# Optimization experiments

Measured on AMD Instinct MI355X. Metric: run time of the kernel, lower is better.

## Reference

```python
import jax, jax.numpy as jnp
from jax import lax
import numpy as np


D_MODEL = 1024
BATCH = 16
SEQ = 2048
DEPTH = 4

GRID_W = 64
CTX_LEN = 256
N_MIXERS = 4
EPS = 1e-6
ROPE_THETA = 10000.0
NEG_INF = -1e30
Q_BLOCK = 128
HEAD_DIM = 64
D_FF = -(-(8 * D_MODEL) // (3 * 256)) * 256
SWA_HEADS = D_MODEL // HEAD_DIM
SWA_KV_HEADS = 4
SWA_WINDOW = 128
NA_HEADS = D_MODEL // HEAD_DIM
NA_KH = 8
NA_KW = 16
NA_QCB = 16
NA_SLAB = 2 * NA_KW
POOL_WINDOWS = (2, 4, 8, 16)
POOL_GROUPS = len(POOL_WINDOWS)
POOL_DG = D_MODEL // POOL_GROUPS
MLA_HEADS = 16
MLA_NOPE = 64
MLA_ROPE = 32
MLA_V = 64
MLA_Q_RANK = 256
MLA_KV_RANK = 128


def n_layers_of(m):
    return len(range(m, DEPTH, N_MIXERS))


def rms_norm(x, g):
    xf = x.astype(jnp.float32)
    y = xf * lax.rsqrt(jnp.mean(xf * xf, axis=-1, keepdims=True) + EPS)
    return (y * g.astype(jnp.float32)).astype(x.dtype)


def modulate(x, g, shift, scale):
    return rms_norm(x, g) * (1 + scale) + shift


def rope_1d(x, pos):
    half = x.shape[-1] // 2
    freqs = ROPE_THETA ** (-jnp.arange(half, dtype=jnp.float32) / half)
    ang = pos.astype(jnp.float32)[:, None] * freqs[None, :]
    cos = jnp.cos(ang)[:, None, :]
    sin = jnp.sin(ang)[:, None, :]
    xf = x.astype(jnp.float32)
    x1, x2 = xf[..., :half], xf[..., half:]
    return jnp.concatenate([x1 * cos - x2 * sin, x1 * sin + x2 * cos], -1).astype(x.dtype)


def rope_2d_axial(x, length):
    t = jnp.arange(length)
    d = x.shape[-1] // 2
    return jnp.concatenate([rope_1d(x[..., :d], t // GRID_W), rope_1d(x[..., d:], t % GRID_W)], -1)


def softmax_f32(s, sink=None):
    if sink is None:
        return jax.nn.softmax(s, axis=-1)
    sink = jnp.broadcast_to(sink, s.shape[:-1] + (1,))
    return jax.nn.softmax(jnp.concatenate([s, sink], -1), axis=-1)[..., :-1]


def swiglu(h, w_gu, w_down):
    gu = h @ w_gu
    return (jax.nn.silu(gu[..., :D_FF]) * gu[..., D_FF:]) @ w_down


def swa_mixer(a_lat, a_ctx, w_qkv, g_q, g_k, sink, w_o, need_ctx):
    B, L, _ = a_lat.shape
    Lc = a_ctx.shape[1]
    Hq, Hk, dh = SWA_HEADS, SWA_KV_HEADS, HEAD_DIM
    G = Hq // Hk
    nq, nk = Hq * dh, Hk * dh
    scale = dh ** -0.5
    qkv = a_lat @ w_qkv
    q = rope_2d_axial(rms_norm(qkv[..., :nq].reshape(B, L, Hq, dh), g_q), L)
    k = rope_2d_axial(rms_norm(qkv[..., nq:nq + nk].reshape(B, L, Hk, dh), g_k), L)
    v = qkv[..., nq + nk:].reshape(B, L, Hk, dh)
    kv_c = a_ctx @ w_qkv[:, nq:]
    k_c = rms_norm(kv_c[..., :nk].reshape(B, Lc, Hk, dh), g_k)
    v_c = kv_c[..., nk:].reshape(B, Lc, Hk, dh)
    sink_g = sink.astype(jnp.float32).reshape(Hk, G)[None, :, :, None, None]
    nb = L // Q_BLOCK
    span = Q_BLOCK + 2 * SWA_WINDOW
    pad = ((0, 0), (SWA_WINDOW, SWA_WINDOW), (0, 0), (0, 0))
    k_p = jnp.pad(k, pad)
    v_p = jnp.pad(v, pad)
    q_blocks = jnp.moveaxis(q.reshape(B, nb, Q_BLOCK, Hk, G, dh), 1, 0)
    ctx_valid = jnp.ones((Q_BLOCK, Lc), bool)

    def block(args):
        b, q_b = args
        start = b * Q_BLOCK
        k_b = jnp.concatenate([lax.dynamic_slice_in_dim(k_p, start, span, 1), k_c], 1)
        v_b = jnp.concatenate([lax.dynamic_slice_in_dim(v_p, start, span, 1), v_c], 1)
        q_pos = start + jnp.arange(Q_BLOCK)
        k_pos = start - SWA_WINDOW + jnp.arange(span)
        valid = (jnp.abs(q_pos[:, None] - k_pos[None, :]) <= SWA_WINDOW) & (k_pos >= 0) & (k_pos < L)
        valid = jnp.concatenate([valid, ctx_valid], 1)
        s = jnp.einsum('bqhgd,bkhd->bhgqk', q_b, k_b, preferred_element_type=jnp.float32) * scale
        p = softmax_f32(jnp.where(valid, s, NEG_INF), sink_g).astype(v_b.dtype)
        return jnp.einsum('bhgqk,bkhd->bqhgd', p, v_b)

    o = lax.map(block, (jnp.arange(nb), q_blocks))
    y_lat = jnp.moveaxis(o, 0, 1).reshape(B, L, nq) @ w_o
    y_ctx = None
    if need_ctx:
        q_c = rms_norm((a_ctx @ w_qkv[:, :nq]).reshape(B, Lc, Hk, G, dh), g_q)
        s = jnp.einsum('bqhgd,bkhd->bhgqk', q_c, k_c, preferred_element_type=jnp.float32) * scale
        p = softmax_f32(s, sink_g).astype(v_c.dtype)
        y_ctx = jnp.einsum('bhgqk,bkhd->bqhgd', p, v_c).reshape(B, Lc, nq) @ w_o
    return y_lat, y_ctx


def na_mixer(a_lat, a_ctx, w_qkv, g_q, g_k, rpb, w_o, need_ctx):
    B, L, _ = a_lat.shape
    Lc = a_ctx.shape[1]
    H, dh = NA_HEADS, HEAD_DIM
    n = H * dh
    scale = dh ** -0.5
    rows = L // GRID_W
    kh = min(NA_KH, rows)
    qkv = a_lat @ w_qkv
    q = rms_norm(qkv[..., :n].reshape(B, rows, GRID_W, H, dh), g_q)
    k = rms_norm(qkv[..., n:2 * n].reshape(B, rows, GRID_W, H, dh), g_k)
    v = qkv[..., 2 * n:].reshape(B, rows, GRID_W, H, dh)
    kv_c = a_ctx @ w_qkv[:, n:]
    k_c = rms_norm(kv_c[..., :n].reshape(B, Lc, H, dh), g_k)
    v_c = kv_c[..., n:].reshape(B, Lc, H, dh)
    ncb = GRID_W // NA_QCB
    q_col = np.arange(GRID_W).reshape(ncb, NA_QCB)
    slab0 = [int(s) for s in np.clip(np.arange(ncb) * NA_QCB - NA_KW // 2, 0, GRID_W - NA_SLAB)]
    col_start = np.clip(q_col - NA_KW // 2, 0, GRID_W - NA_KW)
    key_col = np.asarray(slab0)[:, None] + np.arange(NA_SLAB)
    kc3 = key_col[:, None, :]
    col_valid = (kc3 >= col_start[..., None]) & (kc3 < col_start[..., None] + NA_KW)
    dc_idx = (np.clip(kc3 - q_col[..., None], -(NA_KW - 1), NA_KW - 1) + NA_KW - 1)[:, :, None, :]
    nkey = kh * NA_SLAB
    valid_lat = np.broadcast_to(col_valid[:, :, None, :], (ncb, NA_QCB, kh, NA_SLAB)).reshape(ncb, NA_QCB, nkey)
    valid = jnp.asarray(np.concatenate([valid_lat, np.ones((ncb, NA_QCB, Lc), bool)], -1))
    rpb_f = rpb.astype(jnp.float32)

    def slabs(t):
        return jnp.stack([t[:, :, s:s + NA_SLAB] for s in slab0], 1).reshape(B, ncb, nkey, H, dh)

    def row_step(args):
        r, q_r = args
        r0 = jnp.clip(r - kh // 2, 0, rows - kh)
        k_s = slabs(lax.dynamic_slice_in_dim(k, r0, kh, 1))
        v_s = slabs(lax.dynamic_slice_in_dim(v, r0, kh, 1))
        dr_idx = (r0 + jnp.arange(kh) - r + NA_KH - 1)[None, None, :, None]
        bias = rpb_f[:, dr_idx, dc_idx].reshape(H, ncb, NA_QCB, nkey)
        q_b = q_r.reshape(B, ncb, NA_QCB, H, dh)
        s_lat = jnp.einsum('bjqhd,bjkhd->bhjqk', q_b, k_s, preferred_element_type=jnp.float32) * scale + bias
        s_ctx = jnp.einsum('bjqhd,bkhd->bhjqk', q_b, k_c, preferred_element_type=jnp.float32) * scale
        p = softmax_f32(jnp.where(valid, jnp.concatenate([s_lat, s_ctx], -1), NEG_INF)).astype(v.dtype)
        o = (jnp.einsum('bhjqk,bjkhd->bjqhd', p[..., :nkey], v_s)
             + jnp.einsum('bhjqk,bkhd->bjqhd', p[..., nkey:], v_c))
        return o.reshape(B, GRID_W, H, dh)

    o = lax.map(row_step, (jnp.arange(rows), jnp.moveaxis(q, 1, 0)))
    y_lat = jnp.moveaxis(o, 0, 1).reshape(B, L, n) @ w_o
    y_ctx = None
    if need_ctx:
        q_c = rms_norm((a_ctx @ w_qkv[:, :n]).reshape(B, Lc, H, dh), g_q)
        s = jnp.einsum('bqhd,bkhd->bhqk', q_c, k_c, preferred_element_type=jnp.float32) * scale
        p = softmax_f32(s).astype(v_c.dtype)
        y_ctx = jnp.einsum('bhqk,bkhd->bqhd', p, v_c).reshape(B, Lc, n) @ w_o
    return y_lat, y_ctx


def multi_pool(h):
    B, L, _ = h.shape
    hf = h.astype(jnp.float32)
    cs = jnp.pad(lax.cumsum(hf, axis=1), ((0, 0), (1, 0), (0, 0)))
    t = jnp.arange(L)
    outs = []
    for g, w in enumerate(POOL_WINDOWS):
        lo = jnp.clip(t - w // 2, 0, L)
        hi = jnp.clip(t - w // 2 + w, 0, L)
        cg = cs[..., g * POOL_DG:(g + 1) * POOL_DG]
        outs.append((cg[:, hi] - cg[:, lo]) / (hi - lo).astype(jnp.float32)[None, :, None])
    return (jnp.concatenate(outs, -1) - hf).astype(h.dtype)


def pool_mixer(a_lat, a_ctx, w, b, scale, need_ctx):
    def mix(h):
        B, L, _ = h.shape
        p = multi_pool(h).reshape(B, L, POOL_GROUPS, POOL_DG)
        y = jnp.einsum('blgc,gcd->blgd', p, w) + b
        return y.reshape(B, L, D_MODEL) * scale
    return mix(a_lat), (mix(a_ctx) if need_ctx else None)


def mla_mixer(a_lat, a_ctx, w_a, g_cq, g_ckv, w_uq, w_ukv, g_q, g_k, w_o, need_ctx):
    H, dn, dr, dv = MLA_HEADS, MLA_NOPE, MLA_ROPE, MLA_V
    dqk = dn + dr
    qr = MLA_Q_RANK
    scale = dqk ** -0.5

    def queries(cq_raw):
        B_, L_, _ = cq_raw.shape
        c_q = rms_norm(cq_raw, g_cq)
        return rms_norm((c_q @ w_uq).reshape(B_, L_, H, dqk), g_q)

    def keys_values(kv_raw):
        B_, L_, _ = kv_raw.shape
        c_kv = rms_norm(kv_raw[..., :MLA_KV_RANK], g_ckv)
        k_r = jnp.broadcast_to(kv_raw[..., MLA_KV_RANK:][:, :, None, :], (B_, L_, H, dr))
        kv = (c_kv @ w_ukv).reshape(B_, L_, H, dn + dv)
        k = rms_norm(jnp.concatenate([kv[..., :dn], k_r], -1), g_k)
        return k, kv[..., dn:]

    def rope_part(t):
        return jnp.concatenate([t[..., :dn], rope_2d_axial(t[..., dn:], t.shape[1])], -1)

    B, L, _ = a_lat.shape
    Lc = a_ctx.shape[1]
    proj = a_lat @ w_a
    q = rope_part(queries(proj[..., :qr]))
    k, v = keys_values(proj[..., qr:])
    k = rope_part(k)
    if need_ctx:
        proj_c = a_ctx @ w_a
        q_c = queries(proj_c[..., :qr])
        kv_raw_c = proj_c[..., qr:]
    else:
        kv_raw_c = a_ctx @ w_a[:, qr:]
    k_c, v_c = keys_values(kv_raw_c)
    k_all = jnp.concatenate([k, k_c], 1)
    v_all = jnp.concatenate([v, v_c], 1)
    nb = L // Q_BLOCK
    q_blocks = jnp.moveaxis(q.reshape(B, nb, Q_BLOCK, H, dqk), 1, 0)

    def block(q_b):
        s = jnp.einsum('bqhd,bkhd->bhqk', q_b, k_all, preferred_element_type=jnp.float32) * scale
        p = softmax_f32(s).astype(v_all.dtype)
        return jnp.einsum('bhqk,bkhd->bqhd', p, v_all)

    o = lax.map(block, q_blocks)
    y_lat = jnp.moveaxis(o, 0, 1).reshape(B, L, H * dv) @ w_o
    y_ctx = None
    if need_ctx:
        s = jnp.einsum('bqhd,bkhd->bhqk', q_c, k_c, preferred_element_type=jnp.float32) * scale
        p = softmax_f32(s).astype(v_c.dtype)
        y_ctx = jnp.einsum('bhqk,bkhd->bqhd', p, v_c).reshape(B, Lc, H * dv) @ w_o
    return y_lat, y_ctx


def setup_inputs(seed: int = 0) -> dict:
    key = jax.random.key(seed)
    ks = iter(jax.random.split(key, 48))
    f32 = jnp.float32

    def nrm(shape, fan_in, gain=1.0):
        return jax.random.normal(next(ks), shape, f32) * (gain * fan_in ** -0.5)

    def gains(shape):
        return 1.0 + 0.05 * jax.random.normal(next(ks), shape, f32)

    def small(shape, s=0.01):
        return s * jax.random.normal(next(ks), shape, f32)

    D = D_MODEL
    nA, nB, nC, nD = (n_layers_of(m) for m in range(N_MIXERS))
    dqk = MLA_NOPE + MLA_ROPE
    return {
        'x': jax.random.normal(next(ks), (BATCH, SEQ, D), f32),
        'c': jax.random.normal(next(ks), (BATCH, D), f32),
        'ctx': jax.random.normal(next(ks), (BATCH, CTX_LEN, D), f32),
        'c_ctx': jax.random.normal(next(ks), (D,), f32),
        'w_ada': nrm((DEPTH, D, 6 * D), D, 0.5),
        'b_ada': small((DEPTH, 6 * D)),
        'g_mix': gains((DEPTH, D)),
        'g_ffn': gains((DEPTH, D)),
        'w_gate_up': nrm((DEPTH, D, 2 * D_FF), D),
        'w_down': nrm((DEPTH, D_FF, D), D_FF),
        'swa_w_qkv': nrm((nA, D, (SWA_HEADS + 2 * SWA_KV_HEADS) * HEAD_DIM), D),
        'swa_g_q': gains((nA, HEAD_DIM)),
        'swa_g_k': gains((nA, HEAD_DIM)),
        'swa_sink': small((nA, SWA_HEADS), 0.5),
        'swa_w_o': nrm((nA, SWA_HEADS * HEAD_DIM, D), SWA_HEADS * HEAD_DIM),
        'na_w_qkv': nrm((nB, D, 3 * NA_HEADS * HEAD_DIM), D),
        'na_g_q': gains((nB, HEAD_DIM)),
        'na_g_k': gains((nB, HEAD_DIM)),
        'na_rpb': small((nB, NA_HEADS, 2 * NA_KH - 1, 2 * NA_KW - 1), 0.1),
        'na_w_o': nrm((nB, NA_HEADS * HEAD_DIM, D), NA_HEADS * HEAD_DIM),
        'pool_w': nrm((nC, POOL_GROUPS, POOL_DG, POOL_DG), POOL_DG),
        'pool_b': small((nC, POOL_GROUPS, POOL_DG)),
        'pool_scale': gains((nC, D)),
        'mla_w_a': nrm((nD, D, MLA_Q_RANK + MLA_KV_RANK + MLA_ROPE), D),
        'mla_g_cq': gains((nD, MLA_Q_RANK)),
        'mla_g_ckv': gains((nD, MLA_KV_RANK)),
        'mla_w_uq': nrm((nD, MLA_Q_RANK, MLA_HEADS * dqk), MLA_Q_RANK),
        'mla_w_ukv': nrm((nD, MLA_KV_RANK, MLA_HEADS * (MLA_NOPE + MLA_V)), MLA_KV_RANK),
        'mla_g_q': gains((nD, dqk)),
        'mla_g_k': gains((nD, dqk)),
        'mla_w_o': nrm((nD, MLA_HEADS * MLA_V, D), MLA_HEADS * MLA_V),
    }


def reference(x, c, ctx, c_ctx, w_ada, b_ada, g_mix, g_ffn, w_gate_up, w_down,
              swa_w_qkv, swa_g_q, swa_g_k, swa_sink, swa_w_o,
              na_w_qkv, na_g_q, na_g_k, na_rpb, na_w_o,
              pool_w, pool_b, pool_scale,
              mla_w_a, mla_g_cq, mla_g_ckv, mla_w_uq, mla_w_ukv, mla_g_q, mla_g_k, mla_w_o):
    cond = jax.nn.silu(c)
    cond_c = jax.nn.silu(c_ctx)
    h, hc = x, ctx
    for i in range(DEPTH):
        m, j = i % N_MIXERS, i // N_MIXERS
        need_ctx = i < DEPTH - 1
        mod = (cond @ w_ada[i] + b_ada[i])[:, None, :]
        mod_c = cond_c @ w_ada[i] + b_ada[i]
        sh1, sc1, gt1, sh2, sc2, gt2 = jnp.split(mod, 6, axis=-1)
        sh1c, sc1c, gt1c, sh2c, sc2c, gt2c = jnp.split(mod_c, 6, axis=-1)
        a = modulate(h, g_mix[i], sh1, sc1)
        ac = modulate(hc, g_mix[i], sh1c, sc1c)
        if m == 0:
            y, yc = swa_mixer(a, ac, swa_w_qkv[j], swa_g_q[j], swa_g_k[j], swa_sink[j], swa_w_o[j], need_ctx)
        elif m == 1:
            y, yc = na_mixer(a, ac, na_w_qkv[j], na_g_q[j], na_g_k[j], na_rpb[j], na_w_o[j], need_ctx)
        elif m == 2:
            y, yc = pool_mixer(a, ac, pool_w[j], pool_b[j], pool_scale[j], need_ctx)
        else:
            y, yc = mla_mixer(a, ac, mla_w_a[j], mla_g_cq[j], mla_g_ckv[j], mla_w_uq[j], mla_w_ukv[j],
                              mla_g_q[j], mla_g_k[j], mla_w_o[j], need_ctx)
        h = h + gt1 * y
        h = h + gt2 * swiglu(modulate(h, g_ffn[i], sh2, sc2), w_gate_up[i], w_down[i])
        if need_ctx:
            hc = hc + gt1c * yc
            hc = hc + gt2c * swiglu(modulate(hc, g_ffn[i], sh2c, sc2c), w_gate_up[i], w_down[i])
    return h
```

## Files before the change

### kernel.hip

```cpp
#include <hip/hip_runtime.h>
#include <hip/hip_cooperative_groups.h>
#include <cstdio>
#include <cstdint>
#include <cmath>
namespace cg = cooperative_groups;

namespace pg8 {
#define PG8_LAS __attribute__((address_space(3)))
typedef unsigned short bf16_t;
typedef short bf16x8 __attribute__((ext_vector_type(8)));
typedef float f32x4 __attribute__((ext_vector_type(4)));
typedef unsigned u32x4 __attribute__((ext_vector_type(4)));
constexpr int BM = 256, BK = 64, HALF = 128, HTB = HALF * BK * 2  , STAGE_BYTES = 8 * HTB, NXCD = 8, WGM = 8;

__host__ __device__ __forceinline__ int lds_byte(int r, int c) { const int st = (r >> 4) * 2 + (c >> 5), rr = r & 15, cc = c & 31, ob = rr * 64 + cc * 2; return st * 1024 + (ob ^ (((ob >> 9) & 1) << 5)); }
__host__ __device__ __forceinline__ void stage_rc(int b, int& R, int& C) { const int st = b / 1024, sb = b % 1024, swz = sb ^ (((sb >> 9) & 1) << 5); R = (st >> 1) * 16 + swz / 64; C = (st & 1) * 32 + (swz % 64) / 2; }
__host__ __device__ __forceinline__ int perm32(int rho) { const int n = rho >> 4, i = rho & 15; return 8 * (i >> 2) + 4 * n + (i & 3); }

struct Unit { int pm, pn; };
struct Gemm { const bf16_t* A; const bf16_t* Bt; int M, N, K, lda, ldb, akoff; };

struct StaticOrder {
    int nM, nN, nwg, G, c;
    __host__ __device__ void init(int M, int N, int G_, int c_) { nM = M / BM; nN = N / BM; nwg = nM * nN; G = G_; c = c_; }
    __host__ __device__ bool next(int i, Unit& u) const {
        const long L = (long)i * G + c; if (L >= nwg) return false;
        int wgid = (int)L; { const int q = nwg / NXCD, r = nwg % NXCD, xcd = wgid % NXCD, off = wgid / NXCD; wgid = (xcd < r ? xcd * (q + 1) : r * (q + 1) + (xcd - r) * q) + off; }
        const int nig = WGM * nN, gid = wgid / nig, fm = gid * WGM, gsz = (nM - fm) < WGM ? (nM - fm) : WGM;
        u.pm = fm + ((wgid % nig) % gsz); u.pn = (wgid % nig) / gsz; return true;
    }
    __device__ __forceinline__ void a_ready(const Unit&) const {}
    __device__ __forceinline__ void done(const Unit&) const {}
};

__device__ __forceinline__ unsigned cvt_pk_bf16(float lo, float hi) { unsigned r; asm volatile("v_cvt_pk_bf16_f32 %0, %1, %2" : "=v"(r) : "v"(lo), "v"(hi)); return r; }

struct EpiStore {
    static constexpr bool PERM = true, AFTER_DRAIN = false;
    bf16_t* O; int ldc;
    __device__ __forceinline__ void operator()(const f32x4 (&acc)[2][2][4][2], const Unit& u, int wr, int wc, int fr, int fq) const {
        const int row0 = u.pm * BM + wr * 64 + fr, col0 = u.pn * BM + wc * 32 + 8 * fq;
#pragma unroll
        for (int ai = 0; ai < 2; ++ai)
#pragma unroll
            for (int m = 0; m < 4; ++m) { bf16_t* rowp = O + (size_t)(row0 + ai * HALF + m * 16) * ldc + col0;
#pragma unroll
                for (int bj = 0; bj < 2; ++bj) { const f32x4 v0 = acc[ai][bj][m][0], v1 = acc[ai][bj][m][1];
                    u32x4 w; w.x = cvt_pk_bf16(v0[0], v0[1]); w.y = cvt_pk_bf16(v0[2], v0[3]); w.z = cvt_pk_bf16(v1[0], v1[1]); w.w = cvt_pk_bf16(v1[2], v1[3]);
                    *(u32x4*)(rowp + bj * HALF) = w; } }
    }
};
__device__ __forceinline__ float silu_mul(float g, float u) { return g * u * __builtin_amdgcn_rcpf(1.0f + __builtin_amdgcn_exp2f(-1.4426950408889634f * g)); }
struct EpiSwiglu {
    static constexpr bool PERM = true, AFTER_DRAIN = false;
    bf16_t* O; int ldc;
    __device__ __forceinline__ void operator()(const f32x4 (&acc)[2][2][4][2], const Unit& u, int wr, int wc, int fr, int fq) const {
        const int row0 = u.pm * BM + wr * 64 + fr, col0 = u.pn * HALF + wc * 32 + 8 * fq;
#pragma unroll
        for (int ai = 0; ai < 2; ++ai)
#pragma unroll
            for (int m = 0; m < 4; ++m) { bf16_t* rowp = O + (size_t)(row0 + ai * HALF + m * 16) * ldc + col0;
                const f32x4 g0 = acc[ai][0][m][0], g1 = acc[ai][0][m][1], u0 = acc[ai][1][m][0], u1 = acc[ai][1][m][1];
                u32x4 w; w.x = cvt_pk_bf16(silu_mul(g0[0], u0[0]), silu_mul(g0[1], u0[1])); w.y = cvt_pk_bf16(silu_mul(g0[2], u0[2]), silu_mul(g0[3], u0[3]));
                w.z = cvt_pk_bf16(silu_mul(g1[0], u1[0]), silu_mul(g1[1], u1[1])); w.w = cvt_pk_bf16(silu_mul(g1[2], u1[2]), silu_mul(g1[3], u1[3]));
                *(u32x4*)rowp = w; }
    }
};
constexpr int EP_LAT = 32768, EP_SEQ = 2048, EP_D = 1024, EP_MODLD = 6144;
struct EpiArgs { const float* in[31]; float* out; unsigned char* ws; int ph_lo, ph_hi; };
struct EpiResid {
    static constexpr bool PERM = false, AFTER_DRAIN = false;
    int first;
    int gate_off;
    int pool;
    unsigned mod_byte, hc_byte;
    __device__ __forceinline__ void operator()(const f32x4 (&acc)[2][2][4][2], const Unit& u, int wr, int wc, int fr, int fq) const {
        const __attribute__((address_space(4))) EpiArgs* a = (const __attribute__((address_space(4))) EpiArgs*)__builtin_amdgcn_kernarg_segment_ptr(); asm volatile("" : "+s"(a));
        unsigned char* ws = a->ws; float* HCp = (float*)(ws + hc_byte);
        const float* in_lat = first ? a->in[0] : a->out; const float* in_ctx = first ? a->in[2] : HCp; float* out_lat = a->out; float* out_ctx = HCp;
        const float* gate = (const float*)(ws + mod_byte) + gate_off; const float* bias = pool ? a->in[21] : nullptr; const float* cscale = pool ? a->in[22] : nullptr;
        const int rt = u.pm * BM; const bool isl = rt < EP_LAT; const int b = isl ? rt / EP_SEQ : 16;
        const float* ip = isl ? in_lat : in_ctx - (size_t)EP_LAT * EP_D; float* op = isl ? out_lat : out_ctx - (size_t)EP_LAT * EP_D;
        const int col0 = u.pn * BM + wc * 32 + 4 * fq; const float* gp = gate + (size_t)b * EP_MODLD + col0;
        f32x4 gv[2][2], bv[2][2], sv[2][2];
#pragma unroll
        for (int bj = 0; bj < 2; ++bj)
#pragma unroll
            for (int n = 0; n < 2; ++n) { gv[bj][n] = *(const f32x4*)(gp + bj * HALF + n * 16);
                bv[bj][n] = bias ? *(const f32x4*)(bias + col0 + bj * HALF + n * 16) : (f32x4){0.f, 0.f, 0.f, 0.f};
                sv[bj][n] = cscale ? *(const f32x4*)(cscale + col0 + bj * HALF + n * 16) : (f32x4){1.f, 1.f, 1.f, 1.f}; }
#pragma unroll
        for (int ai = 0; ai < 2; ++ai)
#pragma unroll
            for (int m = 0; m < 4; ++m) { const size_t off = (size_t)(rt + ai * HALF + wr * 64 + m * 16 + fr) * EP_D + col0;
#pragma unroll
                for (int bj = 0; bj < 2; ++bj)
#pragma unroll
                    for (int n = 0; n < 2; ++n) { const f32x4 bs = *(const f32x4*)(ip + off + bj * HALF + n * 16);
                        *(f32x4*)(op + off + bj * HALF + n * 16) = bs + gv[bj][n] * ((acc[ai][bj][m][n] + bv[bj][n]) * sv[bj][n]); } }
    }
};

template <class Epi, class Sched, bool ALIGN_EPI = false, bool SP2 = false>
__device__ __forceinline__ void gemm_phase(PG8_LAS unsigned char* lds, const Gemm g, const Sched& S, const Epi& E) {
    int tid_ = threadIdx.x; asm volatile("" : "+v"(tid_));
    const int tid = tid_, wid = __builtin_amdgcn_readfirstlane(tid >> 6), lane = tid & 63, wr = wid >> 2, wc = wid & 3, fr = lane & 15, fq = lane >> 4;
    const int K = g.K, nt = K / BK;
    unsigned voffA[2], voffB[2];
#pragma unroll
    for (int i = 0; i < 2; ++i) { int R, C; stage_rc(tid * 16 + i * 8192, R, C); const int Rb = Epi::PERM ? ((R & ~31) + perm32(R & 31)) : R;
        voffA[i] = (unsigned)(R * g.lda + C) * 2u; voffB[i] = (unsigned)(Rb * g.ldb + C) * 2u; }
    const size_t kstep = (size_t)(BK * 2);
    const size_t hstepA = (size_t)HALF * g.lda * 2, hstepB = (size_t)HALF * g.ldb * 2;
    const size_t tstepA = 2 * hstepA, tstepB = 2 * hstepB; const size_t akoff = (size_t)g.akoff * 2;
    const unsigned ldsw = (unsigned)wid * 1024u;
    const int aoff = lds_byte(wr * 64 + fr, fq * 8), boff = lds_byte(wc * 32 + fr, fq * 8);
#define PG8_SA(b, h) (((b) * 2 + (h)) * HTB)
#define PG8_SB(b, h) ((4 + (b) * 2 + (h)) * HTB)
#define PG8_STAGE(bufoff, gbase, voff) do { _Pragma("unroll") for (int _i = 0; _i < 2; ++_i) \
        __builtin_amdgcn_global_load_lds((const unsigned*)((const char*)(gbase) + (voff)[_i]), (PG8_LAS unsigned*)(lds + (bufoff) + ldsw + _i * 8192), 16, 0, 0); } while (0)
#define PG8_LDA(dst, b, h) do { _Pragma("unroll") for (int m = 0; m < 4; ++m) _Pragma("unroll") for (int k = 0; k < 2; ++k) dst[m][k] = *(const PG8_LAS bf16x8*)(lds + PG8_SA(b, h) + aoff + m * 2048 + k * 1024); } while (0)
#define PG8_LDB(dst, b, h) do { _Pragma("unroll") for (int n = 0; n < 2; ++n) _Pragma("unroll") for (int k = 0; k < 2; ++k) dst[n][k] = *(const PG8_LAS bf16x8*)(lds + PG8_SB(b, h) + boff + n * 2048 + k * 1024); } while (0)
#define PG8_MMA(ai, bj, At, Bt) do { __builtin_amdgcn_s_setprio(1); _Pragma("unroll") for (int m = 0; m < 4; ++m) _Pragma("unroll") for (int n = 0; n < 2; ++n) _Pragma("unroll") for (int k = 0; k < 2; ++k) \
        acc[ai][bj][m][n] = __builtin_amdgcn_mfma_f32_16x16x32_bf16(Bt[n][k], At[m][k], acc[ai][bj][m][n], 0, 0, 0); __builtin_amdgcn_s_setprio(0); } while (0)
#define PG8_WAIT_V(n) asm volatile("s_waitcnt vmcnt(" #n ")" ::: "memory")
#define PG8_WAIT_L(n) asm volatile("s_waitcnt lgkmcnt(" #n ")" ::: "memory")
#define PG8_BAR __builtin_amdgcn_s_barrier()
#define PG8_SCHED __builtin_amdgcn_sched_barrier(0)
    Unit cur, nxt; int ui = 0;
    if (!S.next(0, cur)) return;
    f32x4 acc[2][2][4][2];
#pragma unroll
    for (int a = 0; a < 2; ++a)
#pragma unroll
        for (int b = 0; b < 2; ++b)
#pragma unroll
            for (int m = 0; m < 4; ++m)
#pragma unroll
                for (int n = 0; n < 2; ++n) acc[a][b][m][n] = (f32x4){0.f, 0.f, 0.f, 0.f};
    bf16x8 At[4][2], B0[2][2], B1[2][2];
    const char* cA = (const char*)g.A + (size_t)cur.pm * tstepA + (size_t)cur.pn * akoff; const char* cB = (const char*)g.Bt + (size_t)cur.pn * tstepB;
    S.a_ready(cur);
    if constexpr (SP2) {
        PG8_STAGE(PG8_SB(0, 0), cB, voffB); PG8_STAGE(PG8_SB(0, 1), cB + hstepB, voffB); PG8_STAGE(PG8_SA(0, 0), cA, voffA); PG8_STAGE(PG8_SA(0, 1), cA + hstepA, voffA);
        if (wr == 1) PG8_BAR;
        PG8_WAIT_V(2); PG8_BAR;
        PG8_STAGE(PG8_SB(1, 0), cB + kstep, voffB); PG8_STAGE(PG8_SA(1, 0), cA + kstep, voffA); PG8_STAGE(PG8_SB(1, 1), cB + hstepB + kstep, voffB);
        PG8_WAIT_V(6); PG8_BAR;
    } else {
        PG8_STAGE(PG8_SB(0, 0), cB, voffB); PG8_STAGE(PG8_SA(0, 0), cA, voffA); PG8_STAGE(PG8_SB(0, 1), cB + hstepB, voffB); PG8_STAGE(PG8_SA(0, 1), cA + hstepA, voffA);
        if (wr == 1) PG8_BAR;
        PG8_WAIT_V(4); PG8_BAR;
        PG8_STAGE(PG8_SB(1, 0), cB + kstep, voffB); PG8_STAGE(PG8_SA(1, 0), cA + kstep, voffA); PG8_STAGE(PG8_SB(1, 1), cB + hstepB + kstep, voffB);
        PG8_WAIT_V(6); PG8_BAR;
    }
    for (;;) {
        const bool has_next = S.next(ui + 1, nxt);
        const char* nA = has_next ? (const char*)g.A + (size_t)nxt.pm * tstepA + (size_t)nxt.pn * akoff : cA; const char* nB = has_next ? (const char*)g.Bt + (size_t)nxt.pn * tstepB : cB;
        for (int t = 0; t < nt; t += 2) {
            const bool last = (t == nt - 2);
            const char* a1 = cA + (size_t)(t + 1) * kstep;
            const char* a2 = last ? nA : cA + (size_t)(t + 2) * kstep; const char* b2 = last ? nB : cB + (size_t)(t + 2) * kstep;
            const char* a3 = a2 + kstep; const char* b3 = b2 + kstep;
            if (last && has_next) S.a_ready(nxt);
            if constexpr (SP2) {
            PG8_LDB(B0, 0, 0); PG8_LDB(B1, 0, 1); PG8_SCHED; PG8_LDA(At, 0, 0); PG8_STAGE(PG8_SA(1, 1), a1 + hstepA, voffA);
            PG8_WAIT_V(8); PG8_WAIT_L(0); PG8_BAR; PG8_MMA(0, 0, At, B0); PG8_MMA(0, 1, At, B1); PG8_BAR; PG8_SCHED;
            PG8_LDA(At, 0, 1); PG8_STAGE(PG8_SB(0, 0), b2, voffB); PG8_STAGE(PG8_SB(0, 1), b2 + hstepB, voffB); PG8_STAGE(PG8_SA(0, 0), a2, voffA);
            PG8_WAIT_V(8); PG8_WAIT_L(0); PG8_BAR; PG8_MMA(1, 0, At, B0); PG8_MMA(1, 1, At, B1); PG8_BAR; PG8_SCHED;
            PG8_LDB(B0, 1, 0); PG8_LDB(B1, 1, 1); PG8_SCHED; PG8_LDA(At, 1, 0); PG8_STAGE(PG8_SA(0, 1), a2 + hstepA, voffA);
            PG8_WAIT_V(8); PG8_WAIT_L(0); PG8_BAR; PG8_MMA(0, 0, At, B0); PG8_MMA(0, 1, At, B1); PG8_BAR; PG8_SCHED;
            PG8_LDA(At, 1, 1); PG8_STAGE(PG8_SB(1, 0), b3, voffB); PG8_STAGE(PG8_SB(1, 1), b3 + hstepB, voffB); PG8_STAGE(PG8_SA(1, 0), a3, voffA);
            PG8_WAIT_V(8); PG8_WAIT_L(0); PG8_BAR; PG8_MMA(1, 0, At, B0); PG8_MMA(1, 1, At, B1); PG8_BAR; PG8_SCHED;
            } else {
            PG8_LDB(B0, 0, 0); PG8_SCHED; PG8_LDA(At, 0, 0); PG8_STAGE(PG8_SA(1, 1), a1 + hstepA, voffA);
            PG8_WAIT_L(8); PG8_BAR; PG8_WAIT_L(0); PG8_MMA(0, 0, At, B0); PG8_BAR; PG8_SCHED;
            PG8_LDB(B1, 0, 1); PG8_STAGE(PG8_SB(0, 0), b2, voffB);
            PG8_BAR; PG8_WAIT_L(0); PG8_MMA(0, 1, At, B1); PG8_BAR;
            PG8_LDA(At, 0, 1); PG8_STAGE(PG8_SA(0, 0), a2, voffA);
            PG8_BAR; PG8_WAIT_L(0); PG8_MMA(1, 0, At, B0); PG8_BAR; PG8_SCHED;
            PG8_STAGE(PG8_SB(0, 1), b2 + hstepB, voffB);
            PG8_WAIT_V(6); PG8_BAR; PG8_MMA(1, 1, At, B1); PG8_BAR;
            PG8_LDB(B0, 1, 0); PG8_SCHED; PG8_LDA(At, 1, 0); PG8_STAGE(PG8_SA(0, 1), a2 + hstepA, voffA);
            PG8_WAIT_L(8); PG8_BAR; PG8_WAIT_L(0); PG8_MMA(0, 0, At, B0); PG8_BAR; PG8_SCHED;
            PG8_LDB(B1, 1, 1); PG8_STAGE(PG8_SB(1, 0), b3, voffB);
            PG8_BAR; PG8_WAIT_L(0); PG8_MMA(0, 1, At, B1); PG8_BAR;
            PG8_LDA(At, 1, 1); PG8_STAGE(PG8_SA(1, 0), a3, voffA);
            PG8_BAR; PG8_WAIT_L(0); PG8_MMA(1, 0, At, B0); PG8_BAR; PG8_SCHED;
            PG8_STAGE(PG8_SB(1, 1), b3 + hstepB, voffB);
            PG8_WAIT_V(6); PG8_BAR; PG8_MMA(1, 1, At, B1); PG8_BAR;
            }
        }
        if constexpr (ALIGN_EPI) { if (wr == 0) PG8_BAR; }
        if constexpr (!Epi::AFTER_DRAIN) { E(acc, cur, wr, wc, fr, fq); S.done(cur); }
        if (!has_next) break;
#pragma unroll
        for (int a = 0; a < 2; ++a)
#pragma unroll
            for (int b = 0; b < 2; ++b)
#pragma unroll
                for (int m = 0; m < 4; ++m)
#pragma unroll
                    for (int n = 0; n < 2; ++n) acc[a][b][m][n] = (f32x4){0.f, 0.f, 0.f, 0.f};
        cur = nxt; cA = nA; cB = nB; ++ui;
        if constexpr (ALIGN_EPI) { if (wr == 1) PG8_BAR; }
    }
    PG8_WAIT_V(0);
    if constexpr (!ALIGN_EPI) { if (wr == 0) PG8_BAR; }
    PG8_BAR;
    if constexpr (Epi::AFTER_DRAIN) { E.fused(acc, cur, wr, wc, fr, fq, lds, wid, lane); S.done(cur); }
#undef PG8_SA
#undef PG8_SB
#undef PG8_STAGE
#undef PG8_LDA
#undef PG8_LDB
#undef PG8_MMA
#undef PG8_WAIT_V
#undef PG8_WAIT_L
#undef PG8_BAR
#undef PG8_SCHED
}
}

using pg8::bf16_t; using pg8::bf16x8; using pg8::f32x4; using pg8::u32x4;
typedef float f32x16 __attribute__((ext_vector_type(16)));
typedef unsigned u32x2 __attribute__((ext_vector_type(2)));
#define LAS __attribute__((address_space(3)))
constexpr int DM = 1024, NBATCH = 16, SEQ = 2048, LAT = NBATCH * SEQ, CTXL = 256, NCTX = NBATCH * CTXL, MTOT = LAT + NCTX, DFF = 2816, MODLD = 6 * DM, NMODB = 17;
constexpr float EPS = 1e-6f, LOG2E = 1.4426950408889634f;
constexpr int NTHREADS = 512, NWAVES = 8;
constexpr int LDS_BYTES = 139264;

constexpr size_t MiB = 1u << 20;
constexpr size_t WS_MOD = 0;
constexpr size_t WS_CTL = 1835008;
constexpr size_t WS_W = 2 * MiB;
constexpr size_t SZ_WGU = (size_t)2 * DFF * DM * 2, SZ_WDN = (size_t)DM * DFF * 2;
constexpr size_t WS_WGU = WS_W, WS_WDN = WS_WGU + 4 * SZ_WGU;
constexpr size_t WS_SWA_QKV = WS_WDN + 4 * SZ_WDN, WS_SWA_WO = WS_SWA_QKV + (size_t)1536 * DM * 2;
constexpr size_t WS_NA_QKV = WS_SWA_WO + (size_t)DM * DM * 2, WS_NA_WO = WS_NA_QKV + (size_t)3072 * DM * 2;
constexpr size_t WS_POOL = WS_NA_WO + (size_t)DM * DM * 2;
constexpr size_t WS_MLA_WA = WS_POOL + (size_t)DM * 256 * 2, WS_MLA_WUQ = WS_MLA_WA + (size_t)512 * DM * 2, WS_MLA_WUKV = WS_MLA_WUQ + (size_t)1536 * 256 * 2;
constexpr size_t WS_MLA_WO = WS_MLA_WUKV + (size_t)2048 * 128 * 2, WS_W_END = WS_MLA_WO + (size_t)DM * DM * 2;
constexpr size_t WS_HC = 86 * MiB;
constexpr size_t WS_RA = 102 * MiB;
constexpr size_t WS_RO = WS_RA + 72 * MiB;
constexpr size_t WS_RB = WS_RO + 72 * MiB;
constexpr size_t WS_END = 507 * MiB;
static_assert(WS_W_END <= WS_HC, "weights fit");
static_assert(WS_RB + (size_t)MTOT * 3072 * 2 <= WS_END && WS_RB + (size_t)MTOT * DFF * 2 <= WS_END, "big region");
constexpr size_t WS_PROJ = WS_RO, WS_QR = WS_PROJ + (size_t)MTOT * 512 * 2, WS_KV = WS_QR + (size_t)LAT * 1536 * 2, WS_KR = WS_KV + (size_t)MTOT * 2048 * 2;
static_assert(WS_KR + (size_t)MTOT * 512 * 2 <= WS_END, "mla region");

__device__ __forceinline__ unsigned f2bf(float f) { unsigned u = __builtin_bit_cast(unsigned, f); return (u + 0x7fffu + ((u >> 16) & 1u)) >> 16; }
__device__ __forceinline__ unsigned pk2(float lo, float hi) { return f2bf(lo) | (f2bf(hi) << 16); }
__device__ __forceinline__ float bflo(unsigned w) { return __builtin_bit_cast(float, w << 16); }
__device__ __forceinline__ float bfhi(unsigned w) { return __builtin_bit_cast(float, w & 0xffff0000u); }
__device__ __forceinline__ float wave_sum(float v) {
#pragma unroll
    for (int o = 1; o < 64; o <<= 1) v += __shfl_xor(v, o);
    return v;
}

struct Args { const float* in[31]; float* out; unsigned char* ws; int ph_lo, ph_hi; };
typedef const __attribute__((address_space(4))) Args* KArgs;

__device__ __forceinline__ void transpose_item(const float* W, int K, int N, bf16_t* WT, int drow0, int k0, int n0, LAS float* scr, int lane) {
#pragma unroll 8
    for (int i = 0; i < 32; ++i) { const int kk = 2 * i + (lane >> 5); scr[kk * 33 + (lane & 31)] = W[(size_t)(k0 + kk) * N + n0 + (lane & 31)]; }
    asm volatile("s_waitcnt lgkmcnt(0)" ::: "memory");
    const int c = lane & 7;
#pragma unroll
    for (int j = 0; j < 4; ++j) { const int n = (lane >> 3) + 8 * j; const LAS float* s = scr + (8 * c) * 33 + n;
        u32x4 o; o.x = pk2(s[0 * 33], s[1 * 33]); o.y = pk2(s[2 * 33], s[3 * 33]); o.z = pk2(s[4 * 33], s[5 * 33]); o.w = pk2(s[6 * 33], s[7 * 33]);
        *(u32x4*)(WT + (size_t)(drow0 + n) * K + k0 + 8 * c) = o; }
    asm volatile("s_waitcnt lgkmcnt(0)" ::: "memory");
}
__device__ __forceinline__ void transpose_job(const float* W, int K, int N, bf16_t* WT, int map, int item, LAS float* scr, int lane) {
    const int nblk = N / 32, kb = item / nblk, nb = item % nblk, k0 = 64 * kb, n0 = 32 * nb;
    int drow0 = n0;
    if (map == 1) { const bool up = n0 >= DFF; const int j = up ? n0 - DFF : n0; drow0 = (j >> 7) * 256 + (up ? 128 : 0) + (j & 127); }
    transpose_item(W, K, N, WT, drow0, k0, n0, scr, lane);
}
__device__ __forceinline__ void prologue_phase(const int TID, KArgs a, LAS unsigned char* lds) {
    const int tid = TID, lane = tid & 63, wave = tid >> 6;
    unsigned char* ws = a->ws;
    LAS float* scr = (LAS float*)(lds + wave * 16384);
    const int gw = blockIdx.x * NWAVES + wave, NGW = gridDim.x * NWAVES;
    constexpr int I_GU = (DM / 64) * (2 * DFF / 32), I_DN = (DFF / 64) * (DM / 32), I_SQ = (DM / 64) * (1536 / 32), I_SQ2 = (DM / 64) * (DM / 32), I_NQ = (DM / 64) * (3072 / 32);
    constexpr int I_PL = (256 / 64) * (256 / 32), I_WA = (DM / 64) * (416 / 32), I_UQ = (256 / 64) * (1536 / 32), I_UKV = (128 / 64) * (2048 / 32);
    constexpr int NITEMS = 4 * I_GU + 4 * I_DN + I_SQ + I_SQ2 + I_NQ + I_SQ2 + 4 * I_PL + I_WA + I_UQ + I_UKV + I_SQ2;
    for (int it = gw; it < NITEMS; it += NGW) {
        int r = it;
        if (r < 4 * I_GU) { const int l = r / I_GU; transpose_job(a->in[8] + (size_t)l * DM * 2 * DFF, DM, 2 * DFF, (bf16_t*)(ws + WS_WGU + l * SZ_WGU), 1, r % I_GU, scr, lane); continue; } r -= 4 * I_GU;
        if (r < 4 * I_DN) { const int l = r / I_DN; transpose_job(a->in[9] + (size_t)l * DFF * DM, DFF, DM, (bf16_t*)(ws + WS_WDN + l * SZ_WDN), 0, r % I_DN, scr, lane); continue; } r -= 4 * I_DN;
        if (r < I_SQ) { transpose_job(a->in[10], DM, 1536, (bf16_t*)(ws + WS_SWA_QKV), 0, r, scr, lane); continue; } r -= I_SQ;
        if (r < I_SQ2) { transpose_job(a->in[14], DM, DM, (bf16_t*)(ws + WS_SWA_WO), 0, r, scr, lane); continue; } r -= I_SQ2;
        if (r < I_NQ) { transpose_job(a->in[15], DM, 3072, (bf16_t*)(ws + WS_NA_QKV), 0, r, scr, lane); continue; } r -= I_NQ;
        if (r < I_SQ2) { transpose_job(a->in[19], DM, DM, (bf16_t*)(ws + WS_NA_WO), 0, r, scr, lane); continue; } r -= I_SQ2;
        if (r < 4 * I_PL) { const int g = r / I_PL; transpose_job(a->in[20] + (size_t)g * 65536, 256, 256, (bf16_t*)(ws + WS_POOL) + (size_t)g * 65536, 0, r % I_PL, scr, lane); continue; } r -= 4 * I_PL;
        if (r < I_WA) { transpose_job(a->in[23], DM, 416, (bf16_t*)(ws + WS_MLA_WA), 0, r, scr, lane); continue; } r -= I_WA;
        if (r < I_UQ) { transpose_job(a->in[26], 256, 1536, (bf16_t*)(ws + WS_MLA_WUQ), 0, r, scr, lane); continue; } r -= I_UQ;
        if (r < I_UKV) { transpose_job(a->in[27], 128, 2048, (bf16_t*)(ws + WS_MLA_WUKV), 0, r, scr, lane); continue; } r -= I_UKV;
        transpose_job(a->in[30], DM, DM, (bf16_t*)(ws + WS_MLA_WO), 0, r, scr, lane);
    }
    { u32x4* z = (u32x4*)(ws + WS_MLA_WA + (size_t)416 * DM * 2); const int nz = 96 * DM * 2 / 16;
      for (int i = blockIdx.x * NTHREADS + tid; i < nz; i += gridDim.x * NTHREADS) z[i] = (u32x4){0u, 0u, 0u, 0u}; }
    __syncthreads();
    if ((int)blockIdx.x < 384) {
        LAS float* cond = (LAS float*)lds;
        LAS float* red = (LAS float*)(lds + 81920);
        for (int i = tid; i < NMODB * DM; i += NTHREADS) { const int b = i / DM, k = i % DM; const float v = b < 16 ? a->in[1][b * DM + k] : a->in[3][k];
            cond[k * 20 + b] = v / (1.0f + __expf(-v)); }
        __syncthreads();
        const int col = tid & 63, kg = tid >> 6;
        for (int u = blockIdx.x; u < 384; u += gridDim.x) {
            const int l = u / 96, cb = u % 96;
            const float* w = a->in[4] + (size_t)l * DM * MODLD + cb * 64 + col;
            float acc[NMODB];
#pragma unroll
            for (int b = 0; b < NMODB; ++b) acc[b] = 0.f;
#pragma unroll 4
            for (int k = kg * 128; k < kg * 128 + 128; ++k) { const float wv = w[(size_t)k * MODLD]; const LAS float* cp = cond + k * 20;
#pragma unroll
                for (int b = 0; b < NMODB; ++b) acc[b] += cp[b] * wv; }
#pragma unroll
            for (int b = 0; b < NMODB; ++b) red[(kg * NMODB + b) * 64 + col] = acc[b];
            __syncthreads();
            for (int i = tid; i < NMODB * 64; i += NTHREADS) { const int b = i >> 6, c = i & 63; float s = 0.f;
#pragma unroll
                for (int g = 0; g < 8; ++g) s += red[(g * NMODB + b) * 64 + c];
                ((float*)(ws + WS_MOD))[((size_t)l * NMODB + b) * MODLD + cb * 64 + c] = s + a->in[5][l * MODLD + cb * 64 + c]; }
            __syncthreads();
        }
    }
}

__device__ __forceinline__ void norm_phase(const int TID, const float* in_lat, const float* in_ctx, int M, const float* g, const float* sh, const float* sc, bf16_t* A) {
    const int lane = TID & 63, wave = TID >> 6;
    const int gw = blockIdx.x * NWAVES + wave, NGW = gridDim.x * NWAVES;
    f32x4 gv[4];
#pragma unroll
    for (int j = 0; j < 4; ++j) gv[j] = *(const f32x4*)(g + 4 * lane + 256 * j);
    for (int row = gw; row < M; row += NGW) {
        const float* xr = row < LAT ? in_lat + (size_t)row * DM : in_ctx + (size_t)(row - LAT) * DM;
        const int b = row < LAT ? row / SEQ : 16;
        f32x4 v[4]; float s = 0.f;
#pragma unroll
        for (int j = 0; j < 4; ++j) { v[j] = *(const f32x4*)(xr + 4 * lane + 256 * j); s += (v[j].x * v[j].x + v[j].y * v[j].y) + (v[j].z * v[j].z + v[j].w * v[j].w); }
        const float rstd = 1.0f / sqrtf(wave_sum(s) * (1.0f / DM) + EPS);
        const float* shp = sh + (size_t)b * MODLD + 4 * lane; const float* scp = sc + (size_t)b * MODLD + 4 * lane;
        bf16_t* op = A + (size_t)row * DM + 4 * lane;
#pragma unroll
        for (int j = 0; j < 4; ++j) { const f32x4 s4 = *(const f32x4*)(scp + 256 * j), h4 = *(const f32x4*)(shp + 256 * j);
            const f32x4 y = (v[j] * rstd * gv[j]) * (s4 + 1.0f) + h4;
            u32x2 w; w.x = pk2(y.x, y.y); w.y = pk2(y.z, y.w); *(u32x2*)(op + 256 * j) = w; }
    }
}

template <int HALFD> __device__ __forceinline__ void rope_table(const int TID, LAS float* tab) {
    for (int i = TID; i < 64 * HALFD; i += NTHREADS) { const int pos = i / HALFD, f = i % HALFD;
        const float fr = powf(10000.0f, -(float)f / (float)HALFD); float sn, cs; sincosf((float)pos * fr, &sn, &cs); tab[2 * i] = cs; tab[2 * i + 1] = sn; }
    __syncthreads();
}

__device__ __forceinline__ void qknorm_phase(const int TID, bf16_t* QKV, int ld, int nq, int nk, const float* gq, const float* gk, bool rope, float qscale, LAS unsigned char* lds) {
    LAS float* tab = (LAS float*)lds;
    if (rope) rope_table<16>(TID, tab);
    const int lane = TID & 63, wave = TID >> 6, l16 = lane & 15;
    const int gw = blockIdx.x * NWAVES + wave, NGW = gridDim.x * NWAVES;
    const f32x4 gq4 = *(const f32x4*)(gq + 4 * l16), gk4 = *(const f32x4*)(gk + 4 * l16);
    const int npass = (nq + nk) / 4;
    for (int row = gw; row < MTOT; row += NGW) {
        const bool dorope = rope && row < LAT; const int t = row & (SEQ - 1);
        const int pos = (l16 & 8) ? (t & 63) : (t >> 6); const int fi = 4 * (l16 & 3); const bool x2 = (l16 & 4) != 0;
        f32x4 cs = {1.f, 1.f, 1.f, 1.f}, sn = {0.f, 0.f, 0.f, 0.f};
        if (dorope) {
#pragma unroll
            for (int j = 0; j < 4; ++j) { cs[j] = tab[2 * (pos * 16 + fi + j)]; sn[j] = tab[2 * (pos * 16 + fi + j) + 1]; } }
        for (int p = 0; p < npass; ++p) {
            const int hh = 4 * p + (lane >> 4); const bool isq = hh < nq;
            bf16_t* ptr = QKV + (size_t)row * ld + hh * 64 + 4 * l16;
            const u32x2 w = *(const u32x2*)ptr;
            f32x4 x = {bflo(w.x), bfhi(w.x), bflo(w.y), bfhi(w.y)};
            float s = (x.x * x.x + x.y * x.y) + (x.z * x.z + x.w * x.w);
            s += __shfl_xor(s, 1); s += __shfl_xor(s, 2); s += __shfl_xor(s, 4); s += __shfl_xor(s, 8);
            const float rstd = 1.0f / sqrtf(s * (1.0f / 64.0f) + EPS);
            x = x * rstd * (isq ? gq4 : gk4);
            f32x4 o;
#pragma unroll
            for (int j = 0; j < 4; ++j) { const float other = __shfl_xor(x[j], 4); o[j] = x2 ? (other * sn[j] + x[j] * cs[j]) : (x[j] * cs[j] - other * sn[j]); }
            if (isq) o = o * qscale;
            u32x2 wo; wo.x = pk2(o.x, o.y); wo.y = pk2(o.z, o.w); *(u32x2*)ptr = wo;
        }
    }
}

__device__ __forceinline__ void mlanorm1_phase(const int TID, bf16_t* PROJ, const float* gcq, const float* gckv) {
    const int lane = TID & 63, wave = TID >> 6;
    const int gw = blockIdx.x * NWAVES + wave, NGW = gridDim.x * NWAVES;
    const f32x4 g1 = *(const f32x4*)(gcq + 4 * lane);
    const float g2a = gckv[2 * lane], g2b = gckv[2 * lane + 1];
    for (int row = gw; row < MTOT; row += NGW) {
        bf16_t* p = PROJ + (size_t)row * 512;
        const u32x2 w = *(const u32x2*)(p + 4 * lane); const unsigned w2 = *(const unsigned*)(p + 256 + 2 * lane);
        f32x4 x = {bflo(w.x), bfhi(w.x), bflo(w.y), bfhi(w.y)}; float ya = bflo(w2), yb = bfhi(w2);
        const float s1 = wave_sum((x.x * x.x + x.y * x.y) + (x.z * x.z + x.w * x.w)), s2 = wave_sum(ya * ya + yb * yb);
        const float r1 = 1.0f / sqrtf(s1 * (1.0f / 256.0f) + EPS), r2 = 1.0f / sqrtf(s2 * (1.0f / 128.0f) + EPS);
        x = x * r1 * g1; ya *= r2 * g2a; yb *= r2 * g2b;
        u32x2 wo; wo.x = pk2(x.x, x.y); wo.y = pk2(x.z, x.w); *(u32x2*)(p + 4 * lane) = wo; *(unsigned*)(p + 256 + 2 * lane) = pk2(ya, yb);
    }
}
__device__ __forceinline__ void mlanorm2_phase(const int TID, bf16_t* QR, bf16_t* KV, const bf16_t* PROJ, bf16_t* KR, const float* gq, const float* gk, float qscale, LAS unsigned char* lds) {
    LAS float* tab = (LAS float*)lds;
    rope_table<8>(TID, tab);
    const int lane = TID & 63, wave = TID >> 6, l32 = lane & 31, hs = lane >> 5;
    const int gw = blockIdx.x * NWAVES + wave, NGW = gridDim.x * NWAVES;
    const float gq0 = gq[l32], gq1 = gq[l32 + 32], gq2 = gq[l32 + 64], gk0 = gk[l32], gk1 = gk[l32 + 32], gk2 = gk[l32 + 64];
    const int fi = l32 & 7; const bool x2 = (l32 & 8) != 0, colpos = (l32 & 16) != 0;
    for (int row = gw; row < MTOT; row += NGW) {
        const bool islat = row < LAT; const int t = row & (SEQ - 1); const int pos = colpos ? (t & 63) : (t >> 6);
        float cs = 1.f, sn = 0.f; if (islat) { cs = tab[2 * (pos * 8 + fi)]; sn = tab[2 * (pos * 8 + fi) + 1]; }
        if (islat) {
            for (int p = 0; p < 8; ++p) { bf16_t* q = QR + (size_t)row * 1536 + (2 * p + hs) * 96;
                float a = bflo((unsigned)q[l32]), b = bflo((unsigned)q[l32 + 32]), c = bflo((unsigned)q[l32 + 64]);
                float s = a * a + b * b + c * c; s += __shfl_xor(s, 1); s += __shfl_xor(s, 2); s += __shfl_xor(s, 4); s += __shfl_xor(s, 8); s += __shfl_xor(s, 16);
                const float rstd = 1.0f / sqrtf(s * (1.0f / 96.0f) + EPS);
                a *= rstd * gq0; b *= rstd * gq1; c *= rstd * gq2;
                const float other = __shfl_xor(c, 8); c = x2 ? (other * sn + c * cs) : (c * cs - other * sn);
                q[l32] = (bf16_t)f2bf(a * qscale); q[l32 + 32] = (bf16_t)f2bf(b * qscale); q[l32 + 64] = (bf16_t)f2bf(c * qscale); }
        }
        const float kr = bflo((unsigned)PROJ[(size_t)row * 512 + 384 + l32]);
        for (int p = 0; p < 8; ++p) { const int hh = 2 * p + hs; bf16_t* k = KV + (size_t)row * 2048 + hh * 128;
            float a = bflo((unsigned)k[l32]), b = bflo((unsigned)k[l32 + 32]), c = kr;
            float s = a * a + b * b + c * c; s += __shfl_xor(s, 1); s += __shfl_xor(s, 2); s += __shfl_xor(s, 4); s += __shfl_xor(s, 8); s += __shfl_xor(s, 16);
            const float rstd = 1.0f / sqrtf(s * (1.0f / 96.0f) + EPS);
            a *= rstd * gk0; b *= rstd * gk1; c *= rstd * gk2;
            const float other = __shfl_xor(c, 8); c = x2 ? (other * sn + c * cs) : (c * cs - other * sn);
            k[l32] = (bf16_t)f2bf(a); k[l32 + 32] = (bf16_t)f2bf(b); KR[(size_t)row * 512 + hh * 32 + l32] = (bf16_t)f2bf(c); }
    }
}

__device__ __forceinline__ void pool_phase(const int TID, const bf16_t* A, bf16_t* P) {
    const int lane = TID & 63, wave = TID >> 6;
    const int gw = blockIdx.x * NWAVES + wave, NGW = gridDim.x * NWAVES;
    for (int row = gw; row < MTOT; row += NGW) {
        int base, L, t; if (row < LAT) { base = row & ~(SEQ - 1); L = SEQ; t = row - base; } else { const int r = row - LAT; base = LAT + (r & ~(CTXL - 1)); L = CTXL; t = r & (CTXL - 1); }
#pragma unroll
        for (int j = 0; j < 4; ++j) {
            const int w = 2 << j; int lo = t - w / 2, hi = t - w / 2 + w; lo = lo < 0 ? 0 : lo; hi = hi > L ? L : hi;
            f32x4 s = {0.f, 0.f, 0.f, 0.f};
            for (int k = lo; k < hi; ++k) { const u32x2 v = *(const u32x2*)(A + (size_t)(base + k) * DM + 256 * j + 4 * lane); s += (f32x4){bflo(v.x), bfhi(v.x), bflo(v.y), bfhi(v.y)}; }
            const u32x2 v = *(const u32x2*)(A + (size_t)row * DM + 256 * j + 4 * lane); const f32x4 self = {bflo(v.x), bfhi(v.x), bflo(v.y), bfhi(v.y)};
            const f32x4 o = s * (1.0f / (float)(hi - lo)) - self;
            u32x2 wo; wo.x = pk2(o.x, o.y); wo.y = pk2(o.z, o.w); *(u32x2*)(P + (size_t)row * DM + 256 * j + 4 * lane) = wo;
        }
    }
}

typedef short v4i16_t __attribute__((ext_vector_type(4)));
__device__ __forceinline__ int crow16(int r, int hi) { return (r & 3) + 8 * (r >> 2) + 4 * hi; }
template <int MODE> __device__ __forceinline__ void attn_phase(const int TID, KArgs a, LAS unsigned char* lds) {
    constexpr int DQK = MODE == 2 ? 96 : 64, NKS = DQK / 16;
    constexpr int KROWB = DQK * 2 + 16, KBUF = 64 * KROWB, VOFF = 2 * KBUF, BIASOFF = VOFF + 16384;
    const int tid = TID, lane = tid & 63, wid = __builtin_amdgcn_readfirstlane(tid >> 6), r32 = lane & 31, hi = lane >> 5;
    unsigned char* ws = a->ws;
    const bf16_t *Qb, *Kb, *K2b = nullptr, *Vb; bf16_t* Ob; int ldq, ldk;
    if (MODE == 0) { Qb = (const bf16_t*)(ws + WS_RB); ldq = 1536; Kb = Qb + 1024; Vb = Qb + 1280; ldk = 1536; Ob = (bf16_t*)(ws + WS_RO); }
    else if (MODE == 1) { Qb = (const bf16_t*)(ws + WS_RB); ldq = 3072; Kb = Qb + 1024; Vb = Qb + 2048; ldk = 3072; Ob = (bf16_t*)(ws + WS_RO); }
    else { Qb = (const bf16_t*)(ws + WS_QR); ldq = 1536; Kb = (const bf16_t*)(ws + WS_KV); Vb = Kb + 64; K2b = (const bf16_t*)(ws + WS_KR); ldk = 2048; Ob = (bf16_t*)(ws + WS_RA); }
    const int G = gridDim.x, bx = blockIdx.x, vcu = (G % 8 == 0) ? (bx % 8) * (G / 8) + bx / 8 : bx;
    constexpr int NLAT = 2048, NCTXU = MODE == 2 ? 0 : 256;
    const int lat_per = (NLAT + G - 1) / G, ctx_per = (NCTXU + G - 1) / G;
    LAS float* btab = (LAS float*)(lds + BIASOFF);
    const int srow = tid >> 3, sch = tid & 7, s2row = tid >> 2, s2ch = tid & 3;
    const int kst = srow * KROWB + sch * 16, k2st = s2row * KROWB + 128 + s2ch * 16, vst = (sch >> 2) * 4096 + srow * 64 + (sch & 3) * 16;
    const int vrd = (4 * hi + ((lane & 15) >> 2)) * 64 + (16 * ((lane >> 4) & 1) + 4 * (lane & 3)) * 2;
    for (int it = 0; it < lat_per + ctx_per; ++it) {
        const bool ctxu = it >= lat_per;
        const int u = ctxu ? vcu * ctx_per + (it - lat_per) : vcu * lat_per + it;
        if (u >= (ctxu ? NCTXU : NLAT)) continue;
        int b, head, hoff, qrow, NT, lat0 = 0, qtok = 0, jj_lo = 0, rrow = 0, R0 = 0;
        if (MODE == 0) {
            if (!ctxu) { b = u >> 7; const int kvh = (u >> 5) & 3, qb = u & 31; head = kvh * 4 + (wid >> 1); hoff = kvh * 64; qtok = qb * 64 + (wid & 1) * 32 + r32; qrow = b * SEQ + qtok;
                jj_lo = 2 - qb > 0 ? 2 - qb : 0; const int jj_hi = 33 - qb < 4 ? 33 - qb : 4; lat0 = b * SEQ + qb * 64 - 128 + 64 * jj_lo; NT = 4 + (jj_hi - jj_lo + 1); }
            else { b = u >> 4; const int kvh = (u >> 2) & 3, qb = u & 3; head = kvh * 4 + (wid >> 1); hoff = kvh * 64; qtok = qb * 64 + (wid & 1) * 32 + r32; qrow = LAT + b * CTXL + qtok; NT = 4; }
        } else if (MODE == 1) {
            if (!ctxu) { b = u >> 7; head = (u >> 3) & 15; const int rq = u & 7; hoff = head * 64; rrow = 4 * rq + (wid >> 1); qtok = 32 * (wid & 1) + r32; qrow = b * SEQ + rrow * 64 + qtok;
                R0 = 4 * rq - 4; R0 = R0 < 0 ? 0 : (R0 > 24 ? 24 : R0); int R1 = 4 * rq - 1; R1 = (R1 < 0 ? 0 : (R1 > 24 ? 24 : R1)) + 7; lat0 = b * SEQ + R0 * 64; NT = 4 + (R1 - R0 + 1); }
            else { b = u >> 4; head = u & 15; hoff = head * 64; qrow = LAT + b * CTXL + wid * 32 + r32; NT = 4; }
        } else { b = u >> 7; head = (u >> 3) & 15; const int qb = u & 7; hoff = head * 128; qrow = b * SEQ + qb * 256 + wid * 32 + r32; lat0 = b * SEQ; NT = 4 + 32; }
        const int ctx0 = LAT + b * CTXL;
        bf16x8 qf[NKS];
        { const bf16_t* qp = Qb + (size_t)qrow * ldq + head * DQK + 8 * hi;
#pragma unroll
          for (int ks = 0; ks < NKS; ++ks) qf[ks] = *(const bf16x8*)(qp + 16 * ks); }
        if (MODE == 1 && !ctxu) { const float* rp = a->in[18] + (size_t)head * 465; for (int i = tid; i < 465; i += NTHREADS) btab[64 + i] = rp[i] * LOG2E; }
        u32x4 kreg, k2reg = {0u, 0u, 0u, 0u}, vreg;
#define ATT_TILE_ROW(j) ((j) < 4 ? ctx0 + 64 * (j) : lat0 + 64 * ((j) - 4))
#define ATT_LOAD(j) do { const int kr0_ = ATT_TILE_ROW(j); kreg = *(const u32x4*)(Kb + (size_t)(kr0_ + srow) * ldk + hoff + sch * 8); vreg = *(const u32x4*)(Vb + (size_t)(kr0_ + srow) * ldk + hoff + sch * 8); \
        if (MODE == 2 && tid < 256) k2reg = *(const u32x4*)(K2b + (size_t)(kr0_ + s2row) * 512 + head * 32 + s2ch * 8); } while (0)
#define ATT_STORE(buf) do { *(LAS u32x4*)(lds + (buf) * KBUF + kst) = kreg; *(LAS u32x4*)(lds + VOFF + (buf) * 8192 + vst) = vreg; if (MODE == 2 && tid < 256) *(LAS u32x4*)(lds + (buf) * KBUF + k2st) = k2reg; } while (0)
        ATT_LOAD(0); ATT_STORE(0);
        __syncthreads();
        f32x16 o0, o1;
#pragma unroll
        for (int i = 0; i < 16; ++i) { o0[i] = 0.f; o1[i] = 0.f; }
        float m = -1e30f, l = 0.f;
        int r0w = rrow - 4; r0w = r0w < 0 ? 0 : (r0w > 24 ? 24 : r0w);
        int cs = qtok - 8; cs = cs < 0 ? 0 : (cs > 48 ? 48 : cs);
        for (int j = 0; j < NT; ++j) {
            if (j + 1 < NT) ATT_LOAD(j + 1);
            const int buf = j & 1;
            bool active = true, masked = false; int kr = 0, kstart = 0;
            if (MODE == 0 && j >= 4) { const int jj = jj_lo + (j - 4); masked = (jj == 0 || jj == 4); kstart = (lat0 - b * SEQ) + 64 * (j - 4); }
            if (MODE == 1 && j >= 4) { kr = R0 + (j - 4); active = (kr >= r0w && kr < r0w + 8); masked = true; }
            if (active) {
                const LAS unsigned char* kb = lds + buf * KBUF + r32 * KROWB + hi * 16;
                f32x16 s0, s1;
#pragma unroll
                for (int i = 0; i < 16; ++i) { s0[i] = 0.f; s1[i] = 0.f; }
#pragma unroll
                for (int ks = 0; ks < NKS; ++ks) { const bf16x8 a0 = *(const LAS bf16x8*)(kb + ks * 32), a1 = *(const LAS bf16x8*)(kb + 32 * KROWB + ks * 32);
                    s0 = __builtin_amdgcn_mfma_f32_32x32x16_bf16(a0, qf[ks], s0, 0, 0, 0); s1 = __builtin_amdgcn_mfma_f32_32x32x16_bf16(a1, qf[ks], s1, 0, 0, 0); }
                if (MODE == 0 && masked) { const int d0 = qtok - kstart - 4 * hi + 128;
#pragma unroll
                    for (int i = 0; i < 16; ++i) { const int c = (i & 3) + 8 * (i >> 2); if ((unsigned)(d0 - c) > 256u) s0[i] = -1e30f; if ((unsigned)(d0 - c - 32) > 256u) s1[i] = -1e30f; } }
                if (MODE == 1 && masked) { const LAS float* bp = btab + 64 + (kr - rrow + 7) * 31 + 15 - qtok + 4 * hi; const int e0 = 4 * hi - cs;
#pragma unroll
                    for (int i = 0; i < 16; ++i) { const int c = (i & 3) + 8 * (i >> 2);
                        s0[i] = (unsigned)(e0 + c) < 16u ? s0[i] + bp[c] : -1e30f; s1[i] = (unsigned)(e0 + c + 32) < 16u ? s1[i] + bp[c + 32] : -1e30f; } }
                float mx = fmaxf(s0[0], s1[0]);
#pragma unroll
                for (int i = 1; i < 16; ++i) mx = fmaxf(mx, fmaxf(s0[i], s1[i]));
                mx = fmaxf(mx, __shfl_xor(mx, 32));
                const float mn = fmaxf(m, mx), alpha = __builtin_amdgcn_exp2f(m - mn); m = mn;
                float ls = 0.f;
#pragma unroll
                for (int i = 0; i < 16; ++i) { s0[i] = __builtin_amdgcn_exp2f(s0[i] - mn); s1[i] = __builtin_amdgcn_exp2f(s1[i] - mn); ls += s0[i] + s1[i]; }
                l = l * alpha + ls;
#pragma unroll
                for (int i = 0; i < 16; ++i) { o0[i] *= alpha; o1[i] *= alpha; }
                bf16x8 pf[4];
#pragma unroll
                for (int s = 0; s < 4; ++s) { u32x4 w;
#pragma unroll
                    for (int e = 0; e < 4; ++e) { const int r = 8 * (s & 1) + 2 * e; w[e] = s < 2 ? pg8::cvt_pk_bf16(s0[r], s0[r + 1]) : pg8::cvt_pk_bf16(s1[r], s1[r + 1]); }
                    pf[s] = __builtin_bit_cast(bf16x8, w); }
                const LAS unsigned char* vb = lds + VOFF + buf * 8192 + vrd;
#pragma unroll
                for (int s = 0; s < 4; ++s) {
#pragma unroll
                    for (int dh = 0; dh < 2; ++dh) {
                        const v4i16_t lo = __builtin_amdgcn_ds_read_tr16_b64_v4i16((LAS v4i16_t*)(vb + dh * 4096 + s * 1024));
                        const v4i16_t hh = __builtin_amdgcn_ds_read_tr16_b64_v4i16((LAS v4i16_t*)(vb + dh * 4096 + s * 1024 + 512));
                        const bf16x8 vf = __builtin_shufflevector(lo, hh, 0, 1, 2, 3, 4, 5, 6, 7);
                        if (dh == 0) o0 = __builtin_amdgcn_mfma_f32_32x32x16_bf16(vf, pf[s], o0, 0, 0, 0); else o1 = __builtin_amdgcn_mfma_f32_32x32x16_bf16(vf, pf[s], o1, 0, 0, 0); } }
            }
            if (j + 1 < NT) ATT_STORE(buf ^ 1);
            __syncthreads();
        }
#undef ATT_TILE_ROW
#undef ATT_LOAD
#undef ATT_STORE
        l += __shfl_xor(l, 32);
        if (MODE == 0) l += __builtin_amdgcn_exp2f(a->in[13][head] * LOG2E - m);
        const float inv = 1.0f / l;
        bf16_t* op = Ob + (size_t)qrow * DM + head * 64 + 4 * hi;
#pragma unroll
        for (int g4 = 0; g4 < 4; ++g4) {
            u32x2 w0, w1; w0.x = pg8::cvt_pk_bf16(o0[4 * g4] * inv, o0[4 * g4 + 1] * inv); w0.y = pg8::cvt_pk_bf16(o0[4 * g4 + 2] * inv, o0[4 * g4 + 3] * inv);
            w1.x = pg8::cvt_pk_bf16(o1[4 * g4] * inv, o1[4 * g4 + 1] * inv); w1.y = pg8::cvt_pk_bf16(o1[4 * g4 + 2] * inv, o1[4 * g4 + 3] * inv);
            *(u32x2*)(op + 8 * g4) = w0; *(u32x2*)(op + 32 + 8 * g4) = w1; }
    }
}

enum Kind { K_PRO = 0, K_N1, K_G1, K_QKN, K_ATT, K_G2, K_N2, K_G3, K_G4, K_POOL, K_GPOOL, K_GPROJ, K_MLAN1, K_GUP, K_MLAN2 };
constexpr int NPHASES = 33;
__device__ __forceinline__ void decode_phase(int p, int& L, int& kind) {
    if (p == 0) { L = 0; kind = K_PRO; return; }
    if (p <= 16) { L = (p - 1) >> 3; kind = K_N1 + ((p - 1) & 7); return; }
    if (p <= 22) { L = 2; const int k = p - 17; kind = k == 0 ? K_N1 : k == 1 ? K_POOL : k == 2 ? K_GPOOL : k == 3 ? K_N2 : k == 4 ? K_G3 : K_G4; return; }
    L = 3; const int k = p - 23;
    kind = k == 0 ? K_N1 : k == 1 ? K_GPROJ : k == 2 ? K_MLAN1 : k == 3 ? K_GUP : k == 4 ? K_MLAN2 : k == 5 ? K_ATT : k == 6 ? K_G2 : k == 7 ? K_N2 : k == 8 ? K_G3 : K_G4;
}

#define XB_TMO      128
#define XB_XCNT(j)  (256  + 64 * (j))
#define XB_XSUB(j)  (1280 + 64 * (j))
#define XB_XGEN(j)  (2304 + 64 * (j))
#define XB_TOP      3328
#define XB_TOPGEN   3392
#define XCD_BAR_WORDS 3456
#define XB_SPIN_CAP (1u << 18)

__device__ __forceinline__ unsigned xb_ld(unsigned* p)              { return __hip_atomic_load(p, __ATOMIC_RELAXED, __HIP_MEMORY_SCOPE_AGENT); }
__device__ __forceinline__ unsigned xb_add(unsigned* p, unsigned v) { return __hip_atomic_fetch_add(p, v, __ATOMIC_RELAXED, __HIP_MEMORY_SCOPE_AGENT); }
__device__ __forceinline__ unsigned xb_xcc_id() { return (unsigned)__builtin_amdgcn_s_getreg((3 << 11) | 20) & 0xFu; }
#define XB_SPIN(cond, bar) do { unsigned _sp = 0; while (cond) { __builtin_amdgcn_s_sleep(1); \
    if ((++_sp & 255u) == 0u) { if (xb_ld(&(bar)[XB_TMO])) break; if (_sp > XB_SPIN_CAP) { atomicAdd(&(bar)[XB_TMO], 1u); break; } } } } while (0)

struct XcdBarrier {
    unsigned* bar; unsigned x;
    volatile LAS unsigned* st;
};

__device__ __forceinline__ XcdBarrier xcd_barrier_post(unsigned* bar, volatile LAS unsigned* st) {
    XcdBarrier b; b.bar = bar; b.x = xb_xcc_id(); b.st = st;
    if (threadIdx.x == 0) (void)xb_add(&bar[XB_XCNT(b.x)], 1u);
    return b;
}
__device__ __forceinline__ void xcd_barrier_complete(unsigned* bar, unsigned x, unsigned& nloc, unsigned& nx) {
    const unsigned G = gridDim.x * gridDim.y * gridDim.z;
    unsigned sum, cnt, mine, sp = 0u;
    for (;;) {
        sum = 0u; cnt = 0u; mine = 0u;
#pragma unroll
        for (unsigned j = 0; j < 16; ++j) { const unsigned c = xb_ld(&bar[XB_XCNT(j)]); sum += c; cnt += (c > 0u) ? 1u : 0u; mine = (j == x) ? c : mine; }
        if (sum == G) break;
        __builtin_amdgcn_s_sleep(1);
        if ((++sp & 255u) == 0u) { if (xb_ld(&bar[XB_TMO])) break; if (sp > XB_SPIN_CAP) { atomicAdd(&bar[XB_TMO], 1u); break; } }
    }
    nloc = mine > 0u ? mine : 1u; nx = cnt > 0u ? cnt : 1u;
}

__device__ __forceinline__ void xcd_barrier(const XcdBarrier& b) {
    asm volatile("s_waitcnt vmcnt(0)" ::: "memory");
    __syncthreads();
    if (threadIdx.x == 0) {
        unsigned* bar = b.bar;
        __builtin_amdgcn_s_waitcnt(0);
        unsigned nloc = b.st[0], nx = b.st[1];
        if (nloc == 0u) { xcd_barrier_complete(bar, b.x, nloc, nx); b.st[0] = nloc; b.st[1] = nx; }
        const unsigned old = xb_add(&bar[XB_XSUB(b.x)], 1u);
        const unsigned gen = old / nloc;
        if (old + 1u == (gen + 1u) * nloc) {
            __builtin_amdgcn_fence(__ATOMIC_RELEASE, "agent");
            asm volatile("s_waitcnt vmcnt(0)" ::: "memory");
            const unsigned og = xb_add(&bar[XB_TOP], 1u);
            const unsigned tg = og / nx;
            if (og + 1u == (tg + 1u) * nx) xb_add(&bar[XB_TOPGEN], 1u);
            else XB_SPIN(xb_ld(&bar[XB_TOPGEN]) == tg, bar);
            __builtin_amdgcn_fence(__ATOMIC_ACQUIRE, "agent");
            xb_add(&bar[XB_XGEN(b.x)], 1u);
            asm volatile("s_waitcnt vmcnt(0)" ::: "memory");
        } else {
            XB_SPIN(xb_ld(&bar[XB_XGEN(b.x)]) == gen, bar);
            __builtin_amdgcn_fence(__ATOMIC_ACQUIRE, "agent");
            asm volatile("s_waitcnt vmcnt(0)" ::: "memory");
        }
    }
    __syncthreads();
}

#ifndef PROBE_KIND
#define PROBE_KIND -1
#endif
#ifndef PROBE_N
#define PROBE_N 0
#endif
#ifndef PROBE_SYNC
#define PROBE_SYNC 0
#endif
__global__ void __launch_bounds__(NTHREADS) fwd_kernel(Args a_by_value) {
    extern __shared__ __attribute__((aligned(16))) unsigned char lds_raw[];
    LAS unsigned char* lds = (LAS unsigned char*)lds_raw;
    cg::grid_group grid = cg::this_grid();
    const int ph_lo = a_by_value.ph_lo, ph_hi = a_by_value.ph_hi;
    volatile LAS unsigned* MISC = (volatile LAS unsigned*)(lds + 131072);
    if (threadIdx.x < 4) MISC[threadIdx.x] = 0u;
    __syncthreads();
    const XcdBarrier xbar = xcd_barrier_post((unsigned*)(a_by_value.ws + WS_CTL), MISC);
    if (ph_hi > 4096) grid.sync();
    for (int p = ph_lo; p < ph_hi; ++p) {
        int L, kind; decode_phase(p, L, kind);
        KArgs a = (KArgs)__builtin_amdgcn_kernarg_segment_ptr(); asm volatile("" : "+s"(a));
        unsigned char* ws = a->ws;
        const float* MOD = (const float*)(ws + WS_MOD);
        float* HC = (float*)(ws + WS_HC);
        bf16_t* RA = (bf16_t*)(ws + WS_RA); bf16_t* RO = (bf16_t*)(ws + WS_RO); bf16_t* RB = (bf16_t*)(ws + WS_RB);
        int TID = threadIdx.x; asm volatile("" : "+v"(TID));
        const float* modL = MOD + (size_t)L * NMODB * MODLD;
        const int Mffn = L == 3 ? LAT : MTOT;
        const int nrun = (kind == PROBE_KIND) ? 1 + PROBE_N : 1;
        for (int run = 0; run < nrun; ++run) {
        if (run > 0) xcd_barrier(xbar);
        if (kind == K_PRO) {
            prologue_phase(TID, a, lds);
        } else if (kind == K_N1 || kind == K_N2) {
            const bool first = kind == K_N1;
            const float* il = (L == 0 && first) ? a->in[0] : a->out; const float* ic = (L == 0 && first) ? a->in[2] : HC;
            norm_phase(TID, il, ic, first ? MTOT : Mffn, (first ? a->in[6] : a->in[7]) + L * DM, modL + (first ? 0 : 3 * DM), modL + (first ? DM : 4 * DM), RA);
        } else if (kind == K_G1 || kind == K_GPROJ || kind == K_GUP) {
            const int nrep = kind == K_GUP ? 2 : 1;
            for (int rep = 0; rep < nrep; ++rep) {
                pg8::Gemm g; pg8::EpiStore E;
                if (kind == K_G1) { const int N = L == 0 ? 1536 : 3072; g = pg8::Gemm{RA, (const bf16_t*)(ws + (L == 0 ? WS_SWA_QKV : WS_NA_QKV)), MTOT, N, DM, DM, DM, 0}; E = pg8::EpiStore{RB, N}; }
                else if (kind == K_GPROJ) { g = pg8::Gemm{RA, (const bf16_t*)(ws + WS_MLA_WA), MTOT, 512, DM, DM, DM, 0}; E = pg8::EpiStore{(bf16_t*)(ws + WS_PROJ), 512}; }
                else if (rep == 0) { g = pg8::Gemm{(const bf16_t*)(ws + WS_PROJ), (const bf16_t*)(ws + WS_MLA_WUQ), LAT, 1536, 256, 512, 256, 0}; E = pg8::EpiStore{(bf16_t*)(ws + WS_QR), 1536}; }
                else { g = pg8::Gemm{(const bf16_t*)(ws + WS_PROJ) + 256, (const bf16_t*)(ws + WS_MLA_WUKV), MTOT, 2048, 128, 512, 128, 0}; E = pg8::EpiStore{(bf16_t*)(ws + WS_KV), 2048}; }
                pg8::StaticOrder S; S.init(g.M, g.N, (int)gridDim.x, (int)blockIdx.x);
                pg8::gemm_phase<pg8::EpiStore, pg8::StaticOrder, true, true>(lds, g, S, E);
            }
        } else if (kind == K_G3) {
            pg8::Gemm g{RA, (const bf16_t*)(ws + WS_WGU + (size_t)L * SZ_WGU), Mffn, 2 * DFF, DM, DM, DM, 0};
            pg8::EpiSwiglu E{RB, DFF};
            pg8::StaticOrder S; S.init(g.M, g.N, (int)gridDim.x, (int)blockIdx.x);
            pg8::gemm_phase<pg8::EpiSwiglu, pg8::StaticOrder, true, true>(lds, g, S, E);
        } else if (kind == K_G2 || kind == K_GPOOL || kind == K_G4) {
            pg8::Gemm g; pg8::EpiResid E;
            E.first = (L == 0 && kind == K_G2) ? 1 : 0; E.pool = kind == K_GPOOL ? 1 : 0; E.mod_byte = (unsigned)WS_MOD; E.hc_byte = (unsigned)WS_HC;
            E.gate_off = L * NMODB * MODLD + (kind == K_G4 ? 5 * DM : 2 * DM);
            if (kind == K_G2) { const size_t wo = L == 0 ? WS_SWA_WO : L == 1 ? WS_NA_WO : WS_MLA_WO; g = pg8::Gemm{L == 3 ? RA : RO, (const bf16_t*)(ws + wo), Mffn, DM, DM, DM, DM, 0}; }
            else if (kind == K_GPOOL) { g = pg8::Gemm{RO, (const bf16_t*)(ws + WS_POOL), MTOT, DM, 256, DM, 256, 256}; }
            else { g = pg8::Gemm{RB, (const bf16_t*)(ws + WS_WDN + (size_t)L * SZ_WDN), Mffn, DM, DFF, DFF, DFF, 0}; }
            pg8::StaticOrder S; S.init(g.M, g.N, (int)gridDim.x, (int)blockIdx.x);
            pg8::gemm_phase<pg8::EpiResid, pg8::StaticOrder, true, true>(lds, g, S, E);
        } else if (kind == K_QKN) {
            if (L == 0) qknorm_phase(TID, RB, 1536, 16, 4, a->in[11], a->in[12], true, 0.125f * LOG2E, lds);
            else qknorm_phase(TID, RB, 3072, 16, 16, a->in[16], a->in[17], false, 0.125f * LOG2E, lds);
        } else if (kind == K_ATT) {
            if (L == 0) attn_phase<0>(TID, a, lds); else if (L == 1) attn_phase<1>(TID, a, lds); else attn_phase<2>(TID, a, lds);
        } else if (kind == K_POOL) {
            pool_phase(TID, RA, RO);
        } else if (kind == K_MLAN1) {
            mlanorm1_phase(TID, (bf16_t*)(ws + WS_PROJ), a->in[24], a->in[25]);
        } else if (kind == K_MLAN2) {
            mlanorm2_phase(TID, (bf16_t*)(ws + WS_QR), (bf16_t*)(ws + WS_KV), (const bf16_t*)(ws + WS_PROJ), (bf16_t*)(ws + WS_KR), a->in[28], a->in[29], 0.10206207261596577f * LOG2E, lds);
        }
        }
        if (p + 1 < ph_hi) { xcd_barrier(xbar); for (int e = 0; e < PROBE_SYNC; ++e) xcd_barrier(xbar); }
    }
}

#ifndef MK_PER_PHASE
#define MK_PER_PHASE 0
#endif
extern "C" void kernel_launch(void* const* d_in, const int* in_sizes, int n_in, void* d_out, int out_size, void* d_ws, size_t ws_size, hipStream_t stream) {
    static int grid = 0;
    if (grid == 0) {
        if (n_in != 31 || in_sizes[0] != LAT * DM || out_size != LAT * DM || ws_size < WS_END) { fprintf(stderr, "kernel_launch: unexpected shapes (n_in %d, in0 %d, out %d, ws %zu < %zu)\n", n_in, n_in > 0 ? in_sizes[0] : -1, out_size, ws_size, (size_t)WS_END); grid = -1; return; }
        int dev = 0, cus = 0, per_cu = 0;
        if (hipGetDevice(&dev) != hipSuccess || hipDeviceGetAttribute(&cus, hipDeviceAttributeMultiprocessorCount, dev) != hipSuccess) { fprintf(stderr, "kernel_launch: device query failed\n"); grid = -1; return; }
        if (hipFuncSetAttribute((const void*)fwd_kernel, hipFuncAttributeMaxDynamicSharedMemorySize, LDS_BYTES) != hipSuccess) { fprintf(stderr, "kernel_launch: hipFuncSetAttribute failed\n"); grid = -1; return; }
        if (hipOccupancyMaxActiveBlocksPerMultiprocessor(&per_cu, (const void*)fwd_kernel, NTHREADS, LDS_BYTES) != hipSuccess || per_cu < 1) { fprintf(stderr, "kernel_launch: occupancy query says %d blocks per CU\n", per_cu); per_cu = 1; }
        (void)hipGetLastError();
        grid = cus * (per_cu > 1 ? 1 : per_cu);
    }
    if (grid < 0) return;
    Args a{};
    for (int i = 0; i < 31; ++i) a.in[i] = (const float*)d_in[i];
    a.out = (float*)d_out; a.ws = (unsigned char*)d_ws;
#if MK_PER_PHASE
    for (int p = 0; p < NPHASES; ++p) { a.ph_lo = p; a.ph_hi = p + 1; hipLaunchKernelGGL(fwd_kernel, dim3(grid), dim3(NTHREADS), LDS_BYTES, stream, a); }
#else
    a.ph_lo = 0; a.ph_hi = NPHASES;
    if (hipMemsetAsync((char*)d_ws + WS_CTL, 0, 16384, stream) != hipSuccess) { fprintf(stderr, "kernel_launch: memset of the barrier words failed\n"); return; }
    void* args[] = {&a};
    hipError_t e = hipLaunchCooperativeKernel((const void*)fwd_kernel, dim3(grid), dim3(NTHREADS), args, LDS_BYTES, stream);
    if (e != hipSuccess) fprintf(stderr, "kernel_launch: cooperative launch failed: %s (grid %d)\n", hipGetErrorString(e), grid);
#endif
}
```

Baseline: 5.780 ms.

## Fuse RMS-norm modulate into residual GEMM epilogues and lazy softmax rescale

The residual-add GEMM epilogues now also compute per-row sums of squares. They exchange these partial sums across the four column workgroups of a row panel through global atomics and a spin-wait counter, then write the modulated, normalized bf16 activations for the next stage. This removes separate norm phases, dropping the phase count from 33 to 26 along with their grid barriers. A new panel schedule places the four column tiles of a row on co-resident workgroups. Attention switches to a lazy max update that only rescales when the running max grows past a threshold, folds -m into the MFMA accumulator init, and adds setprio around the MFMA blocks. The cost is intra-phase spin waits, a requirement that the grid be a multiple of 32, and possible numeric drift from the thresholded softmax.

```diff
diff --git a/kernel.hip b/kernel.hip
--- a/kernel.hip
+++ b/kernel.hip
@@ -11,6 +11,7 @@
 typedef short bf16x8 __attribute__((ext_vector_type(8)));
 typedef float f32x4 __attribute__((ext_vector_type(4)));
 typedef unsigned u32x4 __attribute__((ext_vector_type(4)));
+typedef unsigned u32x2 __attribute__((ext_vector_type(2)));
 constexpr int BM = 256, BK = 64, HALF = 128, HTB = HALF * BK * 2  , STAGE_BYTES = 8 * HTB, NXCD = 8, WGM = 8;
 
 __host__ __device__ __forceinline__ int lds_byte(int r, int c) { const int st = (r >> 4) * 2 + (c >> 5), rr = r & 15, cc = c & 31, ob = rr * 64 + cc * 2; return st * 1024 + (ob ^ (((ob >> 9) & 1) << 5)); }
@@ -36,7 +37,7 @@
 __device__ __forceinline__ unsigned cvt_pk_bf16(float lo, float hi) { unsigned r; asm volatile("v_cvt_pk_bf16_f32 %0, %1, %2" : "=v"(r) : "v"(lo), "v"(hi)); return r; }
 
 struct EpiStore {
-    static constexpr bool PERM = true, AFTER_DRAIN = false;
+    static constexpr bool PERM = true, AFTER_DRAIN = false, WITH_LDS = false;
     bf16_t* O; int ldc;
     __device__ __forceinline__ void operator()(const f32x4 (&acc)[2][2][4][2], const Unit& u, int wr, int wc, int fr, int fq) const {
         const int row0 = u.pm * BM + wr * 64 + fr, col0 = u.pn * BM + wc * 32 + 8 * fq;
@@ -52,7 +53,7 @@
 };
 __device__ __forceinline__ float silu_mul(float g, float u) { return g * u * __builtin_amdgcn_rcpf(1.0f + __builtin_amdgcn_exp2f(-1.4426950408889634f * g)); }
 struct EpiSwiglu {
-    static constexpr bool PERM = true, AFTER_DRAIN = false;
+    static constexpr bool PERM = true, AFTER_DRAIN = false, WITH_LDS = false;
     bf16_t* O; int ldc;
     __device__ __forceinline__ void operator()(const f32x4 (&acc)[2][2][4][2], const Unit& u, int wr, int wc, int fr, int fq) const {
         const int row0 = u.pm * BM + wr * 64 + fr, col0 = u.pn * HALF + wc * 32 + 8 * fq;
@@ -69,19 +70,22 @@
 constexpr int EP_LAT = 32768, EP_SEQ = 2048, EP_D = 1024, EP_MODLD = 6144;
 struct EpiArgs { const float* in[31]; float* out; unsigned char* ws; int ph_lo, ph_hi; };
 struct EpiResid {
-    static constexpr bool PERM = false, AFTER_DRAIN = false;
+    static constexpr bool PERM = false, AFTER_DRAIN = false, WITH_LDS = true;
     int first;
     int gate_off;
     int pool;
-    unsigned mod_byte, hc_byte;
-    __device__ __forceinline__ void operator()(const f32x4 (&acc)[2][2][4][2], const Unit& u, int wr, int wc, int fr, int fq) const {
+    int donorm, g_in, g_off, nmod_off;
+    unsigned mod_byte, hc_byte, cnt_byte; size_t a_byte, xbuf_byte;
+    __device__ __forceinline__ void run(f32x4 (&acc)[2][2][4][2], const Unit& u, int wr, int wc, int fr, int fq, PG8_LAS unsigned char* sl, int wid, int lane) const {
         const __attribute__((address_space(4))) EpiArgs* a = (const __attribute__((address_space(4))) EpiArgs*)__builtin_amdgcn_kernarg_segment_ptr(); asm volatile("" : "+s"(a));
         unsigned char* ws = a->ws; float* HCp = (float*)(ws + hc_byte);
         const float* in_lat = first ? a->in[0] : a->out; const float* in_ctx = first ? a->in[2] : HCp; float* out_lat = a->out; float* out_ctx = HCp;
-        const float* gate = (const float*)(ws + mod_byte) + gate_off; const float* bias = pool ? a->in[21] : nullptr; const float* cscale = pool ? a->in[22] : nullptr;
+        const float* MODp = (const float*)(ws + mod_byte);
+        const float* gate = MODp + gate_off; const float* bias = pool ? a->in[21] : nullptr; const float* cscale = pool ? a->in[22] : nullptr;
         const int rt = u.pm * BM; const bool isl = rt < EP_LAT; const int b = isl ? rt / EP_SEQ : 16;
         const float* ip = isl ? in_lat : in_ctx - (size_t)EP_LAT * EP_D; float* op = isl ? out_lat : out_ctx - (size_t)EP_LAT * EP_D;
         const int col0 = u.pn * BM + wc * 32 + 4 * fq; const float* gp = gate + (size_t)b * EP_MODLD + col0;
+        {
         f32x4 gv[2][2], bv[2][2], sv[2][2];
 #pragma unroll
         for (int bj = 0; bj < 2; ++bj)
@@ -97,8 +101,76 @@
                 for (int bj = 0; bj < 2; ++bj)
 #pragma unroll
                     for (int n = 0; n < 2; ++n) { const f32x4 bs = *(const f32x4*)(ip + off + bj * HALF + n * 16);
-                        *(f32x4*)(op + off + bj * HALF + n * 16) = bs + gv[bj][n] * ((acc[ai][bj][m][n] + bv[bj][n]) * sv[bj][n]); } }
-    }
+                        const f32x4 h = bs + gv[bj][n] * ((acc[ai][bj][m][n] + bv[bj][n]) * sv[bj][n]);
+                        if (!donorm) *(f32x4*)(op + off + bj * HALF + n * 16) = h; acc[ai][bj][m][n] = h; } }
+        }
+        if (!donorm) return;
+        PG8_LAS float* P = (PG8_LAS float*)sl; PG8_LAS float* S = P + 1024;
+#pragma unroll
+        for (int ai = 0; ai < 2; ++ai)
+#pragma unroll
+            for (int m = 0; m < 4; ++m) { float s = 0.f;
+#pragma unroll
+                for (int bj = 0; bj < 2; ++bj)
+#pragma unroll
+                    for (int n = 0; n < 2; ++n) { const f32x4 x = acc[ai][bj][m][n]; s += (x[0] * x[0] + x[1] * x[1]) + (x[2] * x[2] + x[3] * x[3]); }
+                s += __shfl_xor(s, 16); s += __shfl_xor(s, 32);
+                if (fq == 0) P[(ai * HALF + wr * 64 + m * 16 + fr) * 4 + wc] = s; }
+        asm volatile("s_waitcnt lgkmcnt(0)" ::: "memory"); __builtin_amdgcn_s_barrier(); asm volatile("" ::: "memory");
+        const int tid = wid * 64 + lane;
+        float* xb = (float*)(ws + xbuf_byte) + ((size_t)u.pm * BM) * 4;
+        unsigned* cnt = (unsigned*)(ws + cnt_byte) + 16 * u.pm;
+        if (tid < BM) { const float s = (P[tid * 4] + P[tid * 4 + 1]) + (P[tid * 4 + 2] + P[tid * 4 + 3]);
+            __hip_atomic_store(xb + tid * 4 + u.pn, s, __ATOMIC_RELAXED, __HIP_MEMORY_SCOPE_AGENT); }
+        asm volatile("s_waitcnt vmcnt(0)" ::: "memory");
+        if (wid < 4 && lane == 0) __hip_atomic_fetch_add(cnt, 1u, __ATOMIC_RELAXED, __HIP_MEMORY_SCOPE_AGENT);
+#pragma unroll
+        for (int ai = 0; ai < 2; ++ai)
+#pragma unroll
+            for (int m = 0; m < 4; ++m) { const size_t off = (size_t)(rt + ai * HALF + wr * 64 + m * 16 + fr) * EP_D + col0;
+#pragma unroll
+                for (int bj = 0; bj < 2; ++bj)
+#pragma unroll
+                    for (int n = 0; n < 2; ++n) *(f32x4*)(op + off + bj * HALF + n * 16) = acc[ai][bj][m][n]; }
+        if (wid == 0) { unsigned sp = 0u;
+            while ((unsigned)__builtin_amdgcn_readfirstlane(__hip_atomic_load(cnt, __ATOMIC_RELAXED, __HIP_MEMORY_SCOPE_AGENT)) < 16u) { __builtin_amdgcn_s_sleep(2); if (++sp > (1u << 22)) break; }
+            __builtin_amdgcn_fence(__ATOMIC_ACQUIRE, "agent"); }
+        asm volatile("s_waitcnt lgkmcnt(0)" ::: "memory"); __builtin_amdgcn_s_barrier(); asm volatile("" ::: "memory");
+        if (tid < BM) { float t = 0.f;
+#pragma unroll
+            for (int k = 0; k < 4; ++k) t += __hip_atomic_load(xb + tid * 4 + k, __ATOMIC_RELAXED, __HIP_MEMORY_SCOPE_AGENT);
+            S[tid] = 1.0f / sqrtf(t * (1.0f / EP_D) + 1e-6f); }
+        asm volatile("s_waitcnt lgkmcnt(0)" ::: "memory"); __builtin_amdgcn_s_barrier(); asm volatile("" ::: "memory");
+        bf16_t* Ap = (bf16_t*)(ws + a_byte);
+        const float* gnp = a->in[g_in] + g_off + col0; const float* shp = MODp + nmod_off + (size_t)b * EP_MODLD + col0; const float* scp = shp + 1024;
+        f32x4 wv[2][2], hv[2][2];
+#pragma unroll
+        for (int bj = 0; bj < 2; ++bj)
+#pragma unroll
+            for (int n = 0; n < 2; ++n) { wv[bj][n] = *(const f32x4*)(gnp + bj * HALF + n * 16) * (*(const f32x4*)(scp + bj * HALF + n * 16) + 1.0f); hv[bj][n] = *(const f32x4*)(shp + bj * HALF + n * 16); }
+#pragma unroll
+        for (int ai = 0; ai < 2; ++ai)
+#pragma unroll
+            for (int m = 0; m < 4; ++m) { const int rl = ai * HALF + wr * 64 + m * 16 + fr; const float rs = S[rl]; bf16_t* arow = Ap + (size_t)(rt + rl) * EP_D + col0;
+#pragma unroll
+                for (int bj = 0; bj < 2; ++bj)
+#pragma unroll
+                    for (int n = 0; n < 2; ++n) { const f32x4 y = (acc[ai][bj][m][n] * rs) * wv[bj][n] + hv[bj][n];
+                        u32x2 w; w.x = cvt_pk_bf16(y[0], y[1]); w.y = cvt_pk_bf16(y[2], y[3]); *(u32x2*)(arow + bj * HALF + n * 16) = w; } }
+    }
+};
+struct PanelOrder {
+    int nM, G, x, y;
+    __device__ void init(int M, int N, int G_, int c_) { nM = M / BM; G = G_; x = c_ & 7; y = c_ >> 3; (void)N; }
+    __device__ bool next(int i, Unit& u) const {
+        const int ppr = G / 4, base = i * ppr; if (base >= nM) return false;
+        int rem = nM - base; rem = rem > ppr ? ppr : rem;
+        const int per_x = (rem + 7) / 8, q = y >> 2; if (q >= per_x) return false;
+        const int pm = base + x * per_x + q; if (pm >= nM) return false;
+        u.pm = pm; u.pn = y & 3; return true;
+    }
+    __device__ __forceinline__ void a_ready(const Unit&) const {}
+    __device__ __forceinline__ void done(const Unit&) const {}
 };
 
 template <class Epi, class Sched, bool ALIGN_EPI = false, bool SP2 = false>
@@ -192,7 +264,7 @@
             }
         }
         if constexpr (ALIGN_EPI) { if (wr == 0) PG8_BAR; }
-        if constexpr (!Epi::AFTER_DRAIN) { E(acc, cur, wr, wc, fr, fq); S.done(cur); }
+        if constexpr (!Epi::AFTER_DRAIN) { if constexpr (Epi::WITH_LDS) E.run(acc, cur, wr, wc, fr, fq, lds + 131072 + 64, wid, lane); else E(acc, cur, wr, wc, fr, fq); S.done(cur); }
         if (!has_next) break;
 #pragma unroll
         for (int a = 0; a < 2; ++a)
@@ -234,6 +306,9 @@
 constexpr size_t MiB = 1u << 20;
 constexpr size_t WS_MOD = 0;
 constexpr size_t WS_CTL = 1835008;
+constexpr size_t WS_CNT = WS_CTL + 16384;
+constexpr size_t CTL_ZERO_BYTES = 16384 + 7 * 144 * 64;
+static_assert(WS_CNT + 7 * 144 * 64 <= 2 * MiB, "control words");
 constexpr size_t WS_W = 2 * MiB;
 constexpr size_t SZ_WGU = (size_t)2 * DFF * DM * 2, SZ_WDN = (size_t)DM * DFF * 2;
 constexpr size_t WS_WGU = WS_W, WS_WDN = WS_WGU + 4 * SZ_WGU;
@@ -246,11 +321,13 @@
 constexpr size_t WS_RA = 102 * MiB;
 constexpr size_t WS_RO = WS_RA + 72 * MiB;
 constexpr size_t WS_RB = WS_RO + 72 * MiB;
-constexpr size_t WS_END = 507 * MiB;
+constexpr size_t WS_XBUF = 507 * MiB;
+constexpr size_t WS_END = WS_XBUF + (size_t)7 * MTOT * 16;
+static_assert(WS_END <= 512 * MiB, "workspace");
 static_assert(WS_W_END <= WS_HC, "weights fit");
-static_assert(WS_RB + (size_t)MTOT * 3072 * 2 <= WS_END && WS_RB + (size_t)MTOT * DFF * 2 <= WS_END, "big region");
+static_assert(WS_RB + (size_t)MTOT * 3072 * 2 <= WS_XBUF && WS_RB + (size_t)MTOT * DFF * 2 <= WS_XBUF, "big region");
 constexpr size_t WS_PROJ = WS_RO, WS_QR = WS_PROJ + (size_t)MTOT * 512 * 2, WS_KV = WS_QR + (size_t)LAT * 1536 * 2, WS_KR = WS_KV + (size_t)MTOT * 2048 * 2;
-static_assert(WS_KR + (size_t)MTOT * 512 * 2 <= WS_END, "mla region");
+static_assert(WS_KR + (size_t)MTOT * 512 * 2 <= WS_XBUF, "mla region");
 
 __device__ __forceinline__ unsigned f2bf(float f) { unsigned u = __builtin_bit_cast(unsigned, f); return (u + 0x7fffu + ((u >> 16) & 1u)) >> 16; }
 __device__ __forceinline__ unsigned pk2(float lo, float hi) { return f2bf(lo) | (f2bf(hi) << 16); }
@@ -459,6 +536,7 @@
 }
 
 typedef short v4i16_t __attribute__((ext_vector_type(4)));
+constexpr float ATT_THR = 8.0f;
 __device__ __forceinline__ int crow16(int r, int hi) { return (r & 3) + 8 * (r >> 2) + 4 * hi; }
 template <int MODE> __device__ __forceinline__ void attn_phase(const int TID, KArgs a, LAS unsigned char* lds) {
     constexpr int DQK = MODE == 2 ? 96 : 64, NKS = DQK / 16;
@@ -506,7 +584,10 @@
         f32x16 o0, o1;
 #pragma unroll
         for (int i = 0; i < 16; ++i) { o0[i] = 0.f; o1[i] = 0.f; }
-        float m = -1e30f, l = 0.f;
+        float m = 0.f, l = 0.f;
+        f32x16 negm;
+#pragma unroll
+        for (int i = 0; i < 16; ++i) negm[i] = 0.f;
         int r0w = rrow - 4; r0w = r0w < 0 ? 0 : (r0w > 24 ? 24 : r0w);
         int cs = qtok - 8; cs = cs < 0 ? 0 : (cs > 48 ? 48 : cs);
         for (int j = 0; j < NT; ++j) {
@@ -518,11 +599,11 @@
             if (active) {
                 const LAS unsigned char* kb = lds + buf * KBUF + r32 * KROWB + hi * 16;
                 f32x16 s0, s1;
-#pragma unroll
-                for (int i = 0; i < 16; ++i) { s0[i] = 0.f; s1[i] = 0.f; }
+                __builtin_amdgcn_s_setprio(1);
 #pragma unroll
                 for (int ks = 0; ks < NKS; ++ks) { const bf16x8 a0 = *(const LAS bf16x8*)(kb + ks * 32), a1 = *(const LAS bf16x8*)(kb + 32 * KROWB + ks * 32);
-                    s0 = __builtin_amdgcn_mfma_f32_32x32x16_bf16(a0, qf[ks], s0, 0, 0, 0); s1 = __builtin_amdgcn_mfma_f32_32x32x16_bf16(a1, qf[ks], s1, 0, 0, 0); }
+                    s0 = __builtin_amdgcn_mfma_f32_32x32x16_bf16(a0, qf[ks], ks == 0 ? negm : s0, 0, 0, 0); s1 = __builtin_amdgcn_mfma_f32_32x32x16_bf16(a1, qf[ks], ks == 0 ? negm : s1, 0, 0, 0); }
+                __builtin_amdgcn_s_setprio(0);
                 if (MODE == 0 && masked) { const int d0 = qtok - kstart - 4 * hi + 128;
 #pragma unroll
                     for (int i = 0; i < 16; ++i) { const int c = (i & 3) + 8 * (i >> 2); if ((unsigned)(d0 - c) > 256u) s0[i] = -1e30f; if ((unsigned)(d0 - c - 32) > 256u) s1[i] = -1e30f; } }
@@ -530,17 +611,22 @@
 #pragma unroll
                     for (int i = 0; i < 16; ++i) { const int c = (i & 3) + 8 * (i >> 2);
                         s0[i] = (unsigned)(e0 + c) < 16u ? s0[i] + bp[c] : -1e30f; s1[i] = (unsigned)(e0 + c + 32) < 16u ? s1[i] + bp[c + 32] : -1e30f; } }
-                float mx = fmaxf(s0[0], s1[0]);
-#pragma unroll
-                for (int i = 1; i < 16; ++i) mx = fmaxf(mx, fmaxf(s0[i], s1[i]));
-                mx = fmaxf(mx, __shfl_xor(mx, 32));
-                const float mn = fmaxf(m, mx), alpha = __builtin_amdgcn_exp2f(m - mn); m = mn;
+                float mxa = __builtin_fmaxf(__builtin_fmaxf(s0[0], s0[1]), s1[0]), mxb = __builtin_fmaxf(__builtin_fmaxf(s0[2], s0[3]), s1[1]); mxa = __builtin_fmaxf(__builtin_fmaxf(mxa, s1[2]), s1[3]);
+#pragma unroll
+                for (int i = 4; i < 16; i += 4) { mxa = __builtin_fmaxf(__builtin_fmaxf(mxa, s0[i]), s0[i + 1]); mxb = __builtin_fmaxf(__builtin_fmaxf(mxb, s0[i + 2]), s0[i + 3]);
+                    mxa = __builtin_fmaxf(__builtin_fmaxf(mxa, s1[i]), s1[i + 1]); mxb = __builtin_fmaxf(__builtin_fmaxf(mxb, s1[i + 2]), s1[i + 3]); }
+                float mx = __builtin_fmaxf(mxa, mxb);
+                { const auto rr = __builtin_amdgcn_permlane32_swap(__float_as_uint(mx), __float_as_uint(mx), false, false); mx = __builtin_fmaxf(__uint_as_float(rr[0]), __uint_as_float(rr[1])); }
+                if (j == 0 || __any(mx > ATT_THR)) {
+                    const float dl = j == 0 ? mx : __builtin_fmaxf(mx, 0.f); m += dl;
+                    const float f = j == 0 ? 0.f : __builtin_amdgcn_exp2f(-dl); l *= f;
+#pragma unroll
+                    for (int i = 0; i < 16; ++i) { s0[i] -= dl; s1[i] -= dl; o0[i] *= f; o1[i] *= f; negm[i] = -m; }
+                }
                 float ls = 0.f;
 #pragma unroll
-                for (int i = 0; i < 16; ++i) { s0[i] = __builtin_amdgcn_exp2f(s0[i] - mn); s1[i] = __builtin_amdgcn_exp2f(s1[i] - mn); ls += s0[i] + s1[i]; }
-                l = l * alpha + ls;
-#pragma unroll
-                for (int i = 0; i < 16; ++i) { o0[i] *= alpha; o1[i] *= alpha; }
+                for (int i = 0; i < 16; ++i) { s0[i] = __builtin_amdgcn_exp2f(s0[i]); s1[i] = __builtin_amdgcn_exp2f(s1[i]); ls += s0[i] + s1[i]; }
+                l += ls;
                 bf16x8 pf[4];
 #pragma unroll
                 for (int s = 0; s < 4; ++s) { u32x4 w;
@@ -548,6 +634,7 @@
                     for (int e = 0; e < 4; ++e) { const int r = 8 * (s & 1) + 2 * e; w[e] = s < 2 ? pg8::cvt_pk_bf16(s0[r], s0[r + 1]) : pg8::cvt_pk_bf16(s1[r], s1[r + 1]); }
                     pf[s] = __builtin_bit_cast(bf16x8, w); }
                 const LAS unsigned char* vb = lds + VOFF + buf * 8192 + vrd;
+                __builtin_amdgcn_s_setprio(1);
 #pragma unroll
                 for (int s = 0; s < 4; ++s) {
 #pragma unroll
@@ -556,6 +643,7 @@
                         const v4i16_t hh = __builtin_amdgcn_ds_read_tr16_b64_v4i16((LAS v4i16_t*)(vb + dh * 4096 + s * 1024 + 512));
                         const bf16x8 vf = __builtin_shufflevector(lo, hh, 0, 1, 2, 3, 4, 5, 6, 7);
                         if (dh == 0) o0 = __builtin_amdgcn_mfma_f32_32x32x16_bf16(vf, pf[s], o0, 0, 0, 0); else o1 = __builtin_amdgcn_mfma_f32_32x32x16_bf16(vf, pf[s], o1, 0, 0, 0); } }
+                __builtin_amdgcn_s_setprio(0);
             }
             if (j + 1 < NT) ATT_STORE(buf ^ 1);
             __syncthreads();
@@ -576,13 +664,14 @@
 }
 
 enum Kind { K_PRO = 0, K_N1, K_G1, K_QKN, K_ATT, K_G2, K_N2, K_G3, K_G4, K_POOL, K_GPOOL, K_GPROJ, K_MLAN1, K_GUP, K_MLAN2 };
-constexpr int NPHASES = 33;
+constexpr int NPHASES = 26;
 __device__ __forceinline__ void decode_phase(int p, int& L, int& kind) {
     if (p == 0) { L = 0; kind = K_PRO; return; }
-    if (p <= 16) { L = (p - 1) >> 3; kind = K_N1 + ((p - 1) & 7); return; }
-    if (p <= 22) { L = 2; const int k = p - 17; kind = k == 0 ? K_N1 : k == 1 ? K_POOL : k == 2 ? K_GPOOL : k == 3 ? K_N2 : k == 4 ? K_G3 : K_G4; return; }
-    L = 3; const int k = p - 23;
-    kind = k == 0 ? K_N1 : k == 1 ? K_GPROJ : k == 2 ? K_MLAN1 : k == 3 ? K_GUP : k == 4 ? K_MLAN2 : k == 5 ? K_ATT : k == 6 ? K_G2 : k == 7 ? K_N2 : k == 8 ? K_G3 : K_G4;
+    if (p <= 7) { L = 0; const int k = p - 1; kind = k == 0 ? K_N1 : k == 1 ? K_G1 : k == 2 ? K_QKN : k == 3 ? K_ATT : k == 4 ? K_G2 : k == 5 ? K_G3 : K_G4; return; }
+    if (p <= 13) { L = 1; const int k = p - 8; kind = k == 0 ? K_G1 : k == 1 ? K_QKN : k == 2 ? K_ATT : k == 3 ? K_G2 : k == 4 ? K_G3 : K_G4; return; }
+    if (p <= 17) { L = 2; const int k = p - 14; kind = k == 0 ? K_POOL : k == 1 ? K_GPOOL : k == 2 ? K_G3 : K_G4; return; }
+    L = 3; const int k = p - 18;
+    kind = k == 0 ? K_GPROJ : k == 1 ? K_MLAN1 : k == 2 ? K_GUP : k == 3 ? K_MLAN2 : k == 4 ? K_ATT : k == 5 ? K_G2 : k == 6 ? K_G3 : K_G4;
 }
 
 #define XB_TMO      128
@@ -659,6 +748,12 @@
 #ifndef PROBE_N
 #define PROBE_N 0
 #endif
+#ifndef PROBE_L
+#define PROBE_L -1
+#endif
+#ifndef PROBE_PLAIN
+#define PROBE_PLAIN 0
+#endif
 #ifndef PROBE_SYNC
 #define PROBE_SYNC 0
 #endif
@@ -672,8 +767,11 @@
     __syncthreads();
     const XcdBarrier xbar = xcd_barrier_post((unsigned*)(a_by_value.ws + WS_CTL), MISC);
     if (ph_hi > 4096) grid.sync();
-    for (int p = ph_lo; p < ph_hi; ++p) {
+    for (int q = ph_lo * (1 + PROBE_N); q < ph_hi * (1 + PROBE_N); ++q) {
+        const int p = q / (1 + PROBE_N);
         int L, kind; decode_phase(p, L, kind);
+        const bool extra_visit = PROBE_N > 0 && (q % (1 + PROBE_N)) != 0;
+        if (extra_visit && (kind != PROBE_KIND || (PROBE_L >= 0 && L != PROBE_L))) continue;
         KArgs a = (KArgs)__builtin_amdgcn_kernarg_segment_ptr(); asm volatile("" : "+s"(a));
         unsigned char* ws = a->ws;
         const float* MOD = (const float*)(ws + WS_MOD);
@@ -682,15 +780,10 @@
         int TID = threadIdx.x; asm volatile("" : "+v"(TID));
         const float* modL = MOD + (size_t)L * NMODB * MODLD;
         const int Mffn = L == 3 ? LAT : MTOT;
-        const int nrun = (kind == PROBE_KIND) ? 1 + PROBE_N : 1;
-        for (int run = 0; run < nrun; ++run) {
-        if (run > 0) xcd_barrier(xbar);
         if (kind == K_PRO) {
             prologue_phase(TID, a, lds);
-        } else if (kind == K_N1 || kind == K_N2) {
-            const bool first = kind == K_N1;
-            const float* il = (L == 0 && first) ? a->in[0] : a->out; const float* ic = (L == 0 && first) ? a->in[2] : HC;
-            norm_phase(TID, il, ic, first ? MTOT : Mffn, (first ? a->in[6] : a->in[7]) + L * DM, modL + (first ? 0 : 3 * DM), modL + (first ? DM : 4 * DM), RA);
+        } else if (kind == K_N1) {
+            norm_phase(TID, a->in[0], a->in[2], MTOT, a->in[6], modL, modL + DM, RA);
         } else if (kind == K_G1 || kind == K_GPROJ || kind == K_GUP) {
             const int nrep = kind == K_GUP ? 2 : 1;
             for (int rep = 0; rep < nrep; ++rep) {
@@ -703,7 +796,7 @@
                 pg8::gemm_phase<pg8::EpiStore, pg8::StaticOrder, true, true>(lds, g, S, E);
             }
         } else if (kind == K_G3) {
-            pg8::Gemm g{RA, (const bf16_t*)(ws + WS_WGU + (size_t)L * SZ_WGU), Mffn, 2 * DFF, DM, DM, DM, 0};
+            pg8::Gemm g{L == 3 ? RO : RA, (const bf16_t*)(ws + WS_WGU + (size_t)L * SZ_WGU), Mffn, 2 * DFF, DM, DM, DM, 0};
             pg8::EpiSwiglu E{RB, DFF};
             pg8::StaticOrder S; S.init(g.M, g.N, (int)gridDim.x, (int)blockIdx.x);
             pg8::gemm_phase<pg8::EpiSwiglu, pg8::StaticOrder, true, true>(lds, g, S, E);
@@ -711,11 +804,15 @@
             pg8::Gemm g; pg8::EpiResid E;
             E.first = (L == 0 && kind == K_G2) ? 1 : 0; E.pool = kind == K_GPOOL ? 1 : 0; E.mod_byte = (unsigned)WS_MOD; E.hc_byte = (unsigned)WS_HC;
             E.gate_off = L * NMODB * MODLD + (kind == K_G4 ? 5 * DM : 2 * DM);
+            const bool ffn = kind == K_G4;
+            const int Ln = ffn ? L + 1 : L, pi = 2 * L + (ffn ? 1 : 0) - (L == 3 ? 0 : 0);
+            E.donorm = ((ffn && L == 3) || (PROBE_PLAIN && extra_visit)) ? 0 : 1; E.g_in = ffn ? 6 : 7; E.g_off = Ln * DM; E.nmod_off = Ln * NMODB * MODLD + (ffn ? 0 : 3 * DM);
+            E.a_byte = (L == 3 && !ffn) ? WS_RO : WS_RA; E.cnt_byte = (unsigned)(WS_CNT + (size_t)pi * 144 * 64); E.xbuf_byte = WS_XBUF + (size_t)pi * MTOT * 16;
             if (kind == K_G2) { const size_t wo = L == 0 ? WS_SWA_WO : L == 1 ? WS_NA_WO : WS_MLA_WO; g = pg8::Gemm{L == 3 ? RA : RO, (const bf16_t*)(ws + wo), Mffn, DM, DM, DM, DM, 0}; }
             else if (kind == K_GPOOL) { g = pg8::Gemm{RO, (const bf16_t*)(ws + WS_POOL), MTOT, DM, 256, DM, 256, 256}; }
             else { g = pg8::Gemm{RB, (const bf16_t*)(ws + WS_WDN + (size_t)L * SZ_WDN), Mffn, DM, DFF, DFF, DFF, 0}; }
-            pg8::StaticOrder S; S.init(g.M, g.N, (int)gridDim.x, (int)blockIdx.x);
-            pg8::gemm_phase<pg8::EpiResid, pg8::StaticOrder, true, true>(lds, g, S, E);
+            pg8::PanelOrder S; S.init(g.M, g.N, (int)gridDim.x, (int)blockIdx.x);
+            pg8::gemm_phase<pg8::EpiResid, pg8::PanelOrder, true, true>(lds, g, S, E);
         } else if (kind == K_QKN) {
             if (L == 0) qknorm_phase(TID, RB, 1536, 16, 4, a->in[11], a->in[12], true, 0.125f * LOG2E, lds);
             else qknorm_phase(TID, RB, 3072, 16, 16, a->in[16], a->in[17], false, 0.125f * LOG2E, lds);
@@ -728,8 +825,7 @@
         } else if (kind == K_MLAN2) {
             mlanorm2_phase(TID, (bf16_t*)(ws + WS_QR), (bf16_t*)(ws + WS_KV), (const bf16_t*)(ws + WS_PROJ), (bf16_t*)(ws + WS_KR), a->in[28], a->in[29], 0.10206207261596577f * LOG2E, lds);
         }
-        }
-        if (p + 1 < ph_hi) { xcd_barrier(xbar); for (int e = 0; e < PROBE_SYNC; ++e) xcd_barrier(xbar); }
+        if (q + 1 < ph_hi * (1 + PROBE_N)) { xcd_barrier(xbar); for (int e = 0; e < PROBE_SYNC; ++e) xcd_barrier(xbar); }
     }
 }
 
@@ -746,6 +842,7 @@
         if (hipOccupancyMaxActiveBlocksPerMultiprocessor(&per_cu, (const void*)fwd_kernel, NTHREADS, LDS_BYTES) != hipSuccess || per_cu < 1) { fprintf(stderr, "kernel_launch: occupancy query says %d blocks per CU\n", per_cu); per_cu = 1; }
         (void)hipGetLastError();
         grid = cus * (per_cu > 1 ? 1 : per_cu);
+        if (grid % 32 != 0) { fprintf(stderr, "kernel_launch: grid %d is not a multiple of 32 (the fused norm epilogues deal row panels to 4 workgroups per XCD)\n", grid); grid = -1; return; }
     }
     if (grid < 0) return;
     Args a{};
@@ -755,7 +852,7 @@
     for (int p = 0; p < NPHASES; ++p) { a.ph_lo = p; a.ph_hi = p + 1; hipLaunchKernelGGL(fwd_kernel, dim3(grid), dim3(NTHREADS), LDS_BYTES, stream, a); }
 #else
     a.ph_lo = 0; a.ph_hi = NPHASES;
-    if (hipMemsetAsync((char*)d_ws + WS_CTL, 0, 16384, stream) != hipSuccess) { fprintf(stderr, "kernel_launch: memset of the barrier words failed\n"); return; }
+    if (hipMemsetAsync((char*)d_ws + WS_CTL, 0, CTL_ZERO_BYTES, stream) != hipSuccess) { fprintf(stderr, "kernel_launch: memset of the barrier words failed\n"); return; }
     void* args[] = {&a};
     hipError_t e = hipLaunchCooperativeKernel((const void*)fwd_kernel, dim3(grid), dim3(NTHREADS), args, LDS_BYTES, stream);
     if (e != hipSuccess) fprintf(stderr, "kernel_launch: cooperative launch failed: %s (grid %d)\n", hipGetErrorString(e), grid);
```

Measured after the change: 5.513 ms. 4.6% less time.
